# Optimization experiments

Measured on AMD Instinct MI355X. Metric: run time of the kernel, lower is better.

The kernel has to match this reference:

```python
import jax
import jax.numpy as jnp
from jax import lax


D_MODEL = 4096
BATCH = 2
SEQ = 8192
DEPTH = 2

HEAD_DIM = 128
MIX_WIDTH = D_MODEL
A_HEADS = MIX_WIDTH // (2 * HEAD_DIM)
B_HEADS = MIX_WIDTH // (2 * HEAD_DIM)
A_WIDTH = A_HEADS * HEAD_DIM
B_WIDTH = B_HEADS * HEAD_DIM
HGRN_CHUNK = 64
SB_Q_BLOCK = 128
NSA_HEADS = MIX_WIDTH // HEAD_DIM
NSA_KV_HEADS = 4
NSA_GROUP = NSA_HEADS // NSA_KV_HEADS
KV_WIDTH = NSA_KV_HEADS * HEAD_DIM
CMP_LEN = 32
CMP_STRIDE = 16
SLC_LEN = 64
SLC_TOP = 16
WINDOW = 512
NSA_Q_BLOCK = 64
N_MEM = 256
XA_HEADS = 4
XA_WIDTH = XA_HEADS * HEAD_DIM
D_FF = ((8 * D_MODEL // 3 + 255) // 256) * 256
CONV_W = 3
ROPE_THETA = 10000.0
DN_ALPHA = (2 * DEPTH) ** 0.25
DN_BETA = (8 * DEPTH) ** -0.25
N_EVEN = (DEPTH + 1) // 2
N_ODD = DEPTH // 2
LN_EPS = 1e-5
RMS_EPS = 1e-6
NEG_INF = -1e30
FORCE_SCORE = 1e9


def layer_norm(x, g, b):
    xf = x.astype(jnp.float32)
    mu = jnp.mean(xf, axis=-1, keepdims=True)
    var = jnp.mean(jnp.square(xf - mu), axis=-1, keepdims=True)
    y = (xf - mu) * lax.rsqrt(var + LN_EPS) * g.astype(jnp.float32) + b.astype(jnp.float32)
    return y.astype(x.dtype)


def rope(t, pos):
    half = t.shape[-1] // 2
    inv_freq = ROPE_THETA ** (-jnp.arange(half, dtype=jnp.float32) / half)
    ang = pos.astype(jnp.float32)[:, None] * inv_freq[None, :]
    cos = jnp.cos(ang)[None, :, None, :]
    sin = jnp.sin(ang)[None, :, None, :]
    tf = t.astype(jnp.float32)
    t1, t2 = tf[..., :half], tf[..., half:]
    return jnp.concatenate([t1 * cos - t2 * sin, t2 * cos + t1 * sin], axis=-1).astype(t.dtype)


def masked_softmax(s, mask):
    s = jnp.where(mask, s, NEG_INF)
    return jnp.where(mask, jax.nn.softmax(s, axis=-1), 0.0)


def hgrn2_chunked(q, f_logit, i, lb):
    B, S, H, Dk = q.shape
    Dv = i.shape[-1]
    C = HGRN_CHUNK
    NC = S // C
    zf = f_logit.astype(jnp.float32)
    log_f = jnp.log(lb + (1.0 - lb) * jax.nn.sigmoid(zf))
    k = (1.0 - lb) * jax.nn.sigmoid(-zf)

    def chunks(t):
        return t.reshape(B, NC, C, H, t.shape[-1]).transpose(1, 0, 3, 2, 4)

    qc = chunks(q.astype(jnp.float32))
    kc = chunks(k)
    vc = chunks(i.astype(jnp.float32))
    bc = jnp.cumsum(chunks(log_f), axis=3)
    causal = jnp.tril(jnp.ones((C, C), dtype=bool))[:, :, None]

    def step(state, inp):
        q_, k_, v_, b_ = inp
        diff = b_[:, :, :, None, :] - b_[:, :, None, :, :]
        decay = jnp.exp(jnp.where(causal, diff, -jnp.inf))
        scores = jnp.einsum('bhtd,bhtsd->bhts', q_, decay * k_[:, :, None, :, :])
        o = jnp.einsum('bhts,bhsv->bhtv', scores, v_)
        o = o + jnp.einsum('bhtd,bhdv->bhtv', q_ * jnp.exp(b_), state)
        b_last = b_[:, :, -1, :]
        k_dec = k_ * jnp.exp(b_last[:, :, None, :] - b_)
        state = state * jnp.exp(b_last)[..., None] + jnp.einsum('bhsd,bhsv->bhdv', k_dec, v_)
        return state, o

    state0 = jnp.zeros((B, H, Dk, Dv), jnp.float32)
    _, o = lax.scan(step, state0, (qc, kc, vc, bc))
    return o.transpose(1, 0, 3, 2, 4).reshape(B, S, H, Dv)


def stick_breaking_attention(q, k, v):
    B, S, H, Dh = q.shape
    nb = S // SB_Q_BLOCK
    scale = Dh ** -0.5
    key_pos = jnp.arange(S)
    qb = q.reshape(B, nb, SB_Q_BLOCK, H, Dh).transpose(1, 0, 3, 2, 4)

    def block(args):
        q_blk, bi = args
        z = jnp.einsum('bhqd,bshd->bhqs', q_blk, k, preferred_element_type=jnp.float32) * scale
        t = bi * SB_Q_BLOCK + jnp.arange(SB_Q_BLOCK)
        mask = key_pos[None, :] < t[:, None]
        log_1m = jnp.where(mask, jax.nn.log_sigmoid(-z), 0.0)
        rev = lax.cumsum(log_1m, axis=3, reverse=True) - log_1m
        w = jnp.where(mask, jnp.exp(jax.nn.log_sigmoid(z) + rev), 0.0)
        return jnp.einsum('bhqs,bshd->bqhd', w.astype(v.dtype), v)

    out = lax.map(block, (qb, jnp.arange(nb)))
    return out.transpose(1, 0, 2, 3, 4).reshape(B, S, H, Dh)


def hgrn_stickbreak_mixer(h, w_in, lb, norm_w, w_out):
    B, S, _ = h.shape
    proj = h @ w_in
    cuts = [A_WIDTH, 2 * A_WIDTH, 3 * A_WIDTH, 4 * A_WIDTH, 4 * A_WIDTH + B_WIDTH, 4 * A_WIDTH + 2 * B_WIDTH]
    a_q, a_f, a_i, a_g, b_q, b_k, b_v = jnp.split(proj, cuts, axis=-1)

    def heads(t, n):
        return t.reshape(B, S, n, HEAD_DIM)

    o_a = hgrn2_chunked(heads(a_q, A_HEADS), heads(a_f, A_HEADS), heads(a_i, A_HEADS),
                        lb.reshape(A_HEADS, HEAD_DIM))
    gate = jax.nn.silu(heads(a_g, A_HEADS).astype(jnp.float32))
    o_a = o_a * lax.rsqrt(jnp.mean(jnp.square(o_a), axis=-1, keepdims=True) + RMS_EPS) \
        * norm_w.astype(jnp.float32) * gate
    o_b = stick_breaking_attention(heads(b_q, B_HEADS), heads(b_k, B_HEADS), heads(b_v, B_HEADS))
    o = jnp.concatenate([o_a.astype(h.dtype).reshape(B, S, A_WIDTH), o_b.reshape(B, S, B_WIDTH)], axis=-1)
    return o @ w_out


def compress_blocks(t, pos_emb, w1, w2, n_cmp):
    idx = jnp.arange(n_cmp)[:, None] * CMP_STRIDE + jnp.arange(CMP_LEN)[None, :]
    blocks = t[:, idx] + pos_emb[None, None, :, None, :]
    hid = jax.nn.gelu(jnp.einsum('bnlgd,lde->bnge', blocks, w1), approximate=False)
    return jnp.einsum('bnge,ef->bngf', hid, w2)


def nsa_mixer(h, w_in, cmp_pos, cmp_w1, cmp_w2, w_out, pos):
    B, S, _ = h.shape
    G, R, Dh = NSA_KV_HEADS, NSA_GROUP, HEAD_DIM
    scale = Dh ** -0.5
    proj = h @ w_in
    q_w = NSA_HEADS * Dh
    cuts = [q_w + j * KV_WIDTH for j in range(7)]
    q, kc, vc, ks, vs, kw, vw, gl = jnp.split(proj, cuts, axis=-1)
    q = q.reshape(B, S, NSA_HEADS, Dh)
    q_nope = q.reshape(B, S, G, R, Dh)
    q_rot = rope(q, pos).reshape(B, S, G, R, Dh)
    kc, vc, ks, vs, kw, vw = [t.reshape(B, S, G, Dh) for t in (kc, vc, ks, vs, kw, vw)]
    ks = rope(ks, pos)
    kw = rope(kw, pos)
    gates = jax.nn.sigmoid(gl.astype(jnp.float32)).reshape(B, S, G, R, 3)

    n_cmp = (S - CMP_LEN) // CMP_STRIDE + 1
    k_cmp = compress_blocks(kc, cmp_pos[0], cmp_w1[0], cmp_w2[0], n_cmp)
    v_cmp = compress_blocks(vc, cmp_pos[1], cmp_w1[1], cmp_w2[1], n_cmp)
    cmp_start = jnp.arange(n_cmp) * CMP_STRIDE
    cmp_end = cmp_start + CMP_LEN - 1
    n_slc = S // SLC_LEN
    n_top = min(SLC_TOP, n_slc)
    slc_start = jnp.arange(n_slc) * SLC_LEN
    overlap = ((cmp_start[:, None] < slc_start[None, :] + SLC_LEN)
               & (cmp_start[:, None] + CMP_LEN > slc_start[None, :])).astype(jnp.float32)
    k_blocks = ks.reshape(B, n_slc, SLC_LEN, G, Dh).transpose(0, 3, 1, 2, 4)
    v_blocks = vs.reshape(B, n_slc, SLC_LEN, G, Dh).transpose(0, 3, 1, 2, 4)
    b_ix = jnp.arange(B)[:, None, None, None]
    g_ix = jnp.arange(G)[None, :, None, None]
    kw_pad = jnp.pad(kw, ((0, 0), (WINDOW, 0), (0, 0), (0, 0)))
    vw_pad = jnp.pad(vw, ((0, 0), (WINDOW, 0), (0, 0), (0, 0)))
    QB = NSA_Q_BLOCK
    nb = S // QB

    def block(bi):
        q0 = bi * QB
        t = q0 + jnp.arange(QB)
        qr = lax.dynamic_slice_in_dim(q_rot, q0, QB, axis=1)
        qn = lax.dynamic_slice_in_dim(q_nope, q0, QB, axis=1)
        gt = lax.dynamic_slice_in_dim(gates, q0, QB, axis=1)
        s_c = jnp.einsum('bqgrd,bngd->bgrqn', qn, k_cmp, preferred_element_type=jnp.float32) * scale
        p_c = masked_softmax(s_c, cmp_end[None, :] <= t[:, None])
        o_c = jnp.einsum('bgrqn,bngd->bqgrd', p_c.astype(v_cmp.dtype), v_cmp)
        imp = jnp.einsum('bgrqn,nj->bgqj', p_c, overlap)
        cur = t // SLC_LEN
        j = jnp.arange(n_slc)
        forced = (j[None, :] == 0) | (j[None, :] == cur[:, None]) | (j[None, :] == cur[:, None] - 1)
        allowed = j[None, :] * SLC_LEN <= t[:, None]
        score = jnp.where(forced, FORCE_SCORE, jnp.where(allowed, imp, -1.0))
        _, idx = lax.top_k(score, n_top)
        k_sel = k_blocks[b_ix, g_ix, idx]
        v_sel = v_blocks[b_ix, g_ix, idx]
        tok = idx[..., None] * SLC_LEN + jnp.arange(SLC_LEN)
        smask = (tok <= t[None, None, :, None, None]).reshape(B, G, 1, QB, n_top * SLC_LEN)
        s_s = jnp.einsum('bqgrd,bgqkld->bgrqkl', qr, k_sel, preferred_element_type=jnp.float32) * scale
        p_s = masked_softmax(s_s.reshape(B, G, R, QB, n_top * SLC_LEN), smask)
        o_s = jnp.einsum('bgrqkl,bgqkld->bqgrd',
                         p_s.reshape(B, G, R, QB, n_top, SLC_LEN).astype(v_sel.dtype), v_sel)
        kwb = lax.dynamic_slice_in_dim(kw_pad, q0, QB + WINDOW, axis=1)
        vwb = lax.dynamic_slice_in_dim(vw_pad, q0, QB + WINDOW, axis=1)
        kp = q0 - WINDOW + jnp.arange(QB + WINDOW)
        wmask = (kp[None, :] >= 0) & (kp[None, :] <= t[:, None]) & (kp[None, :] > t[:, None] - WINDOW)
        s_w = jnp.einsum('bqgrd,bkgd->bgrqk', qr, kwb, preferred_element_type=jnp.float32) * scale
        p_w = masked_softmax(s_w, wmask)
        o_w = jnp.einsum('bgrqk,bkgd->bqgrd', p_w.astype(vwb.dtype), vwb)
        out = gt[..., 0:1] * o_c + gt[..., 1:2] * o_s + gt[..., 2:3] * o_w
        return out.astype(h.dtype)

    o = lax.map(block, jnp.arange(nb))
    o = o.transpose(1, 0, 2, 3, 4, 5).reshape(B, S, NSA_HEADS * Dh)
    return o @ w_out


def memory_cross_attention(h, mem, w_q, w_kv, w_o):
    B, S, _ = h.shape
    q = (h @ w_q).reshape(B, S, XA_HEADS, HEAD_DIM)
    kv = (mem @ w_kv).reshape(mem.shape[0], mem.shape[1], 2, XA_HEADS, HEAD_DIM)
    k, v = kv[:, :, 0], kv[:, :, 1]
    s = jnp.einsum('bshd,bmhd->bhsm', q, k, preferred_element_type=jnp.float32) * HEAD_DIM ** -0.5
    p = jax.nn.softmax(s, axis=-1)
    o = jnp.einsum('bhsm,bmhd->bshd', p.astype(v.dtype), v).reshape(B, S, XA_WIDTH)
    return o @ w_o


def conv_glu_ffn(h, w_up, conv_w, w_down):
    S = h.shape[1]
    a, u = jnp.split(h @ w_up, 2, axis=-1)
    a_pad = jnp.pad(a, ((0, 0), (CONV_W - 1, 0), (0, 0)))
    c = conv_w[CONV_W - 1] * a
    for tap in range(CONV_W - 1):
        c = c + conv_w[tap] * a_pad[:, tap:tap + S]
    return (jax.nn.gelu(c, approximate=False) * u) @ w_down


def setup_inputs(seed: int = 0) -> dict:
    key = jax.random.key(seed)
    ks = jax.random.split(key, 20)
    D = D_MODEL
    ab_in = 4 * A_WIDTH + 3 * B_WIDTH
    nsa_in = NSA_HEADS * HEAD_DIM + 6 * KV_WIDTH + 3 * NSA_HEADS

    def nrm(k, shape, s):
        return jax.random.normal(k, shape, jnp.float32) * s

    return {
        'x': nrm(ks[0], (BATCH, SEQ, D), 1.0),
        'mem': nrm(ks[1], (BATCH, N_MEM, D), 1.0),
        'ab_w_in': nrm(ks[2], (N_EVEN, D, ab_in), D ** -0.5),
        'hgrn_lb': nrm(ks[3], (N_EVEN + 1, A_WIDTH), 0.1),
        'hgrn_norm_w': 1.0 + nrm(ks[4], (N_EVEN, HEAD_DIM), 0.02),
        'ab_w_out': nrm(ks[5], (N_EVEN, A_WIDTH + B_WIDTH, D), DN_BETA * (A_WIDTH + B_WIDTH) ** -0.5),
        'nsa_w_in': nrm(ks[6], (N_ODD, D, nsa_in), D ** -0.5),
        'nsa_cmp_pos': nrm(ks[7], (N_ODD, 2, CMP_LEN, HEAD_DIM), 0.1),
        'nsa_cmp_w1': nrm(ks[8], (N_ODD, 2, CMP_LEN, HEAD_DIM, HEAD_DIM), (CMP_LEN * HEAD_DIM) ** -0.5),
        'nsa_cmp_w2': nrm(ks[9], (N_ODD, 2, HEAD_DIM, HEAD_DIM), HEAD_DIM ** -0.5),
        'nsa_w_out': nrm(ks[10], (N_ODD, NSA_HEADS * HEAD_DIM, D), DN_BETA * (NSA_HEADS * HEAD_DIM) ** -0.5),
        'xa_w_q': nrm(ks[11], (DEPTH, D, XA_WIDTH), D ** -0.5),
        'xa_w_kv': nrm(ks[12], (DEPTH, D, 2 * XA_WIDTH), D ** -0.5),
        'xa_w_o': nrm(ks[13], (DEPTH, XA_WIDTH, D), DN_BETA * XA_WIDTH ** -0.5),
        'ffn_w_up': nrm(ks[14], (DEPTH, D, 2 * D_FF), D ** -0.5),
        'ffn_conv': nrm(ks[15], (DEPTH, CONV_W, D_FF), CONV_W ** -0.5),
        'ffn_w_down': nrm(ks[16], (DEPTH, D_FF, D), DN_BETA * D_FF ** -0.5),
        'ln_g': 1.0 + nrm(ks[17], (DEPTH, 3, D), 0.02),
        'ln_b': nrm(ks[18], (DEPTH, 3, D), 0.02),
    }


def reference(x, mem, ab_w_in, hgrn_lb, hgrn_norm_w, ab_w_out, nsa_w_in, nsa_cmp_pos, nsa_cmp_w1,
              nsa_cmp_w2, nsa_w_out, xa_w_q, xa_w_kv, xa_w_o, ffn_w_up, ffn_conv, ffn_w_down, ln_g, ln_b):
    S = x.shape[1]
    pos = jnp.arange(S)
    lb_all = jnp.cumsum(jax.nn.softmax(hgrn_lb.astype(jnp.float32), axis=0), axis=0)
    h = x
    for layer in range(DEPTH):
        if layer % 2 == 0:
            e = layer // 2
            mix = hgrn_stickbreak_mixer(h, ab_w_in[e], lb_all[e], hgrn_norm_w[e], ab_w_out[e])
        else:
            o = layer // 2
            mix = nsa_mixer(h, nsa_w_in[o], nsa_cmp_pos[o], nsa_cmp_w1[o], nsa_cmp_w2[o], nsa_w_out[o], pos)
        h = layer_norm(DN_ALPHA * h + mix, ln_g[layer, 0], ln_b[layer, 0])
        h = layer_norm(DN_ALPHA * h + memory_cross_attention(h, mem, xa_w_q[layer], xa_w_kv[layer], xa_w_o[layer]),
                       ln_g[layer, 1], ln_b[layer, 1])
        h = layer_norm(DN_ALPHA * h + conv_glu_ffn(h, ffn_w_up[layer], ffn_conv[layer], ffn_w_down[layer]),
                       ln_g[layer, 2], ln_b[layer, 2])
    return h
```

## Files before the change

### kernel.hip

```cpp
#include <hip/hip_runtime.h>
#include <cstdio>
#include <cstdint>
namespace pg8 {
#define PG8_LAS __attribute__((address_space(3)))
typedef unsigned short bf16_t;
typedef short bf16x8 __attribute__((ext_vector_type(8)));
typedef float f32x4 __attribute__((ext_vector_type(4)));
typedef unsigned u32x4 __attribute__((ext_vector_type(4)));
constexpr int BM = 256, BK = 64, HALF = 128, HTB = HALF * BK * 2  , STAGE_BYTES = 8 * HTB, NXCD = 8, WGM = 8;

__host__ __device__ __forceinline__ int lds_byte(int r, int c) { const int st = (r >> 4) * 2 + (c >> 5), rr = r & 15, cc = c & 31, ob = rr * 64 + cc * 2; return st * 1024 + (ob ^ (((ob >> 9) & 1) << 5)); }
__host__ __device__ __forceinline__ void stage_rc(int b, int& R, int& C) { const int st = b / 1024, sb = b % 1024, swz = sb ^ (((sb >> 9) & 1) << 5); R = (st >> 1) * 16 + swz / 64; C = (st & 1) * 32 + (swz % 64) / 2; }
__host__ __device__ __forceinline__ int perm32(int rho) { const int n = rho >> 4, i = rho & 15; return 8 * (i >> 2) + 4 * n + (i & 3); }

struct Unit { int pm, pn; };
struct Gemm { const bf16_t* A; const bf16_t* Bt; int M, N, K; };

struct StaticOrder {
    int nM, nN, nwg, G, c;
    __host__ __device__ void init(int M, int N, int G_, int c_) { nM = M / BM; nN = N / BM; nwg = nM * nN; G = G_; c = c_; }
    __host__ __device__ bool next(int i, Unit& u) const {
        const long L = (long)i * G + c; if (L >= nwg) return false;
        int wgid = (int)L; { const int q = nwg / NXCD, r = nwg % NXCD, xcd = wgid % NXCD, off = wgid / NXCD; wgid = (xcd < r ? xcd * (q + 1) : r * (q + 1) + (xcd - r) * q) + off; }
        const int nig = WGM * nN, gid = wgid / nig, fm = gid * WGM, gsz = (nM - fm) < WGM ? (nM - fm) : WGM;
        u.pm = fm + ((wgid % nig) % gsz); u.pn = (wgid % nig) / gsz; return true;
    }
    __device__ __forceinline__ void a_ready(const Unit&) const {}
    __device__ __forceinline__ void done(const Unit&) const {}
};

__device__ __forceinline__ unsigned cvt_pk_bf16(float lo, float hi) { unsigned r; asm volatile("v_cvt_pk_bf16_f32 %0, %1, %2" : "=v"(r) : "v"(lo), "v"(hi)); return r; }
typedef float f32x2 __attribute__((ext_vector_type(2)));
__device__ __forceinline__ f32x2 gelu_pk(f32x2 v) {
    const f32x2 av = __builtin_elementwise_abs(v), d = av * 0.2316418882f + 1.0f;
    f32x2 t; t.x = __builtin_amdgcn_rcpf(d.x); t.y = __builtin_amdgcn_rcpf(d.y);
    f32x2 q = t * 0.5307027145f + (-0.7265760135f); q = q * t + 0.7107068705f; q = q * t + (-0.142248368f); q = q * t + 0.127414796f; q = q * t;
    const f32x2 s = (v * v) * (-0.72134752044f);
    f32x2 e; e.x = __builtin_amdgcn_exp2f(s.x); e.y = __builtin_amdgcn_exp2f(s.y);
    const f32x2 m = v * (q * e), r = v - m;
    f32x2 o; o.x = v.x < 0.f ? m.x : r.x; o.y = v.y < 0.f ? m.y : r.y; return o;
}

template <int ACT  > struct EpiBf16 {
    static constexpr bool PERM = true, AFTER_DRAIN = false; static_assert(ACT == 0 || ACT == 1, "EpiBf16: ACT is 0 (none) or 1 (gelu_pk)");
    bf16_t* O; int ldc; const float* bias; int split_cols; size_t split_stride; float scale0;
    __device__ __forceinline__ void operator()(const f32x4 (&acc)[2][2][4][2], const Unit& u, int wr, int wc, int fr, int fq) const {
        const int row0 = u.pm * BM + wr * 64 + fr; int colt = u.pn * BM; bf16_t* base = O;
        float sc = 1.f; if (split_cols) { const int t = colt / split_cols; base += (size_t)t * split_stride; colt -= t * split_cols; if (t == 0) sc = scale0; }
        const int col0 = colt + wc * 32 + 8 * fq, bcol0 = u.pn * BM + wc * 32 + 8 * fq;
        f32x4 bv[2][2];
#pragma unroll
        for (int bj = 0; bj < 2; ++bj)
#pragma unroll
            for (int n = 0; n < 2; ++n) bv[bj][n] = bias ? *(const f32x4*)(bias + bcol0 + bj * HALF + 4 * n) : (f32x4){0.f, 0.f, 0.f, 0.f};
#pragma unroll
        for (int ai = 0; ai < 2; ++ai)
#pragma unroll
            for (int m = 0; m < 4; ++m) { bf16_t* rowp = base + (size_t)(row0 + ai * HALF + m * 16) * ldc + col0;
#pragma unroll
                for (int bj = 0; bj < 2; ++bj) { f32x4 v0 = acc[ai][bj][m][0] + bv[bj][0], v1 = acc[ai][bj][m][1] + bv[bj][1];
                    if (ACT == 1) { f32x2 a = gelu_pk((f32x2){v0[0], v0[1]}), b = gelu_pk((f32x2){v0[2], v0[3]}), c = gelu_pk((f32x2){v1[0], v1[1]}), d = gelu_pk((f32x2){v1[2], v1[3]});
                        v0 = (f32x4){a.x, a.y, b.x, b.y}; v1 = (f32x4){c.x, c.y, d.x, d.y}; }
                    v0 = v0 * sc; v1 = v1 * sc; u32x4 w; w.x = cvt_pk_bf16(v0[0], v0[1]); w.y = cvt_pk_bf16(v0[2], v0[3]); w.z = cvt_pk_bf16(v1[0], v1[1]); w.w = cvt_pk_bf16(v1[2], v1[3]);
                    *(u32x4*)(rowp + bj * HALF) = w; } }
    }
};


struct EpiRes {
    static constexpr bool PERM = false, AFTER_DRAIN = false;
    float* Y; const float* res; int ldc; float alpha;
    __device__ __forceinline__ void operator()(const f32x4 (&acc)[2][2][4][2], const Unit& u, int wr, int wc, int fr, int fq) const {
        const int row0 = u.pm * BM + wr * 64 + fr, col0 = u.pn * BM + wc * 32 + 4 * fq;
#pragma unroll
        for (int ai = 0; ai < 2; ++ai)
#pragma unroll
            for (int m = 0; m < 4; ++m) { const size_t off = (size_t)(row0 + ai * HALF + m * 16) * ldc + col0;
#pragma unroll
                for (int bj = 0; bj < 2; ++bj)
#pragma unroll
                    for (int n = 0; n < 2; ++n) { const f32x4 r = *(const f32x4*)(res + off + bj * HALF + n * 16);
                        *(f32x4*)(Y + off + bj * HALF + n * 16) = r * alpha + acc[ai][bj][m][n]; } }
    }
};
struct RangeOrder {
    int nM, nN, ntot, c0, nw, c;
    __host__ __device__ void init(int M, int N, int c0_, int nw_, int c_) { nM = M / BM; nN = N / BM; ntot = nM * nN; c0 = c0_; nw = nw_; c = c_; }
    __host__ __device__ bool next(int i, Unit& u) const {
        if (c < c0 || c >= c0 + nw) return false;
        const int L = i * nw + (c - c0); if (L >= ntot) return false;
        u.pm = L / nN; u.pn = L % nN; return true;
    }
    __device__ __forceinline__ void a_ready(const Unit&) const {}
    __device__ __forceinline__ void done(const Unit&) const {}
};
template <class Epi, class Sched, bool ALIGN_EPI = false, bool SP2 = false>
__device__ __forceinline__ void gemm_phase(PG8_LAS unsigned char* lds, const Gemm g, const Sched& S, const Epi& E) {
    int tid_l = threadIdx.x; asm volatile("" : "+v"(tid_l)); const int tid = tid_l, wid = __builtin_amdgcn_readfirstlane(tid >> 6), lane = tid & 63, wr = wid >> 2, wc = wid & 3, fr = lane & 15, fq = lane >> 4;
    const int K = g.K, nt = K / BK;
    unsigned voffA[2], voffB[2];
#pragma unroll
    for (int i = 0; i < 2; ++i) { int R, C; stage_rc(tid * 16 + i * 8192, R, C); const int Rb = Epi::PERM ? ((R & ~31) + perm32(R & 31)) : R;
        voffA[i] = (unsigned)(R * K + C) * 2u; voffB[i] = (unsigned)(Rb * K + C) * 2u; }
    const size_t kstep = (size_t)(BK * 2);
    const size_t hstep = (size_t)HALF * K * 2;
    const size_t tstep = 2 * hstep;
    const unsigned ldsw = (unsigned)wid * 1024u;
    const int aoff = lds_byte(wr * 64 + fr, fq * 8), boff = lds_byte(wc * 32 + fr, fq * 8);
#define PG8_SA(b, h) (((b) * 2 + (h)) * HTB)
#define PG8_SB(b, h) ((4 + (b) * 2 + (h)) * HTB)
#define PG8_STAGE(bufoff, gbase, voff) do { _Pragma("unroll") for (int _i = 0; _i < 2; ++_i) \
        __builtin_amdgcn_global_load_lds((const unsigned*)((const char*)(gbase) + (voff)[_i]), (PG8_LAS unsigned*)(lds + (bufoff) + ldsw + _i * 8192), 16, 0, 0); } while (0)
#define PG8_LDA(dst, b, h) do { _Pragma("unroll") for (int m = 0; m < 4; ++m) _Pragma("unroll") for (int k = 0; k < 2; ++k) dst[m][k] = *(const PG8_LAS bf16x8*)(lds + PG8_SA(b, h) + aoff + m * 2048 + k * 1024); } while (0)
#define PG8_LDB(dst, b, h) do { _Pragma("unroll") for (int n = 0; n < 2; ++n) _Pragma("unroll") for (int k = 0; k < 2; ++k) dst[n][k] = *(const PG8_LAS bf16x8*)(lds + PG8_SB(b, h) + boff + n * 2048 + k * 1024); } while (0)
#define PG8_MMA(ai, bj, At, Bt) do { __builtin_amdgcn_s_setprio(1); _Pragma("unroll") for (int m = 0; m < 4; ++m) _Pragma("unroll") for (int n = 0; n < 2; ++n) _Pragma("unroll") for (int k = 0; k < 2; ++k) \
        acc[ai][bj][m][n] = __builtin_amdgcn_mfma_f32_16x16x32_bf16(Bt[n][k], At[m][k], acc[ai][bj][m][n], 0, 0, 0); __builtin_amdgcn_s_setprio(0); } while (0)
#define PG8_WAIT_V(n) asm volatile("s_waitcnt vmcnt(" #n ")" ::: "memory")
#define PG8_WAIT_L(n) asm volatile("s_waitcnt lgkmcnt(" #n ")" ::: "memory")
#define PG8_BAR __builtin_amdgcn_s_barrier()
#define PG8_SCHED __builtin_amdgcn_sched_barrier(0)
    Unit cur, nxt; int ui = 0;
    if (!S.next(0, cur)) return;
    f32x4 acc[2][2][4][2];
#pragma unroll
    for (int a = 0; a < 2; ++a)
#pragma unroll
        for (int b = 0; b < 2; ++b)
#pragma unroll
            for (int m = 0; m < 4; ++m)
#pragma unroll
                for (int n = 0; n < 2; ++n) acc[a][b][m][n] = (f32x4){0.f, 0.f, 0.f, 0.f};
    bf16x8 At[4][2], B0[2][2], B1[2][2];
    const char* cA = (const char*)g.A + (size_t)cur.pm * tstep; const char* cB = (const char*)g.Bt + (size_t)cur.pn * tstep;
    S.a_ready(cur);
    if constexpr (SP2) {
        PG8_STAGE(PG8_SB(0, 0), cB, voffB); PG8_STAGE(PG8_SB(0, 1), cB + hstep, voffB); PG8_STAGE(PG8_SA(0, 0), cA, voffA); PG8_STAGE(PG8_SA(0, 1), cA + hstep, voffA);
        if (wr == 1) PG8_BAR;
        PG8_WAIT_V(2); PG8_BAR;
        PG8_STAGE(PG8_SB(1, 0), cB + kstep, voffB); PG8_STAGE(PG8_SA(1, 0), cA + kstep, voffA); PG8_STAGE(PG8_SB(1, 1), cB + hstep + kstep, voffB);
        PG8_WAIT_V(6); PG8_BAR;
    } else {
        PG8_STAGE(PG8_SB(0, 0), cB, voffB); PG8_STAGE(PG8_SA(0, 0), cA, voffA); PG8_STAGE(PG8_SB(0, 1), cB + hstep, voffB); PG8_STAGE(PG8_SA(0, 1), cA + hstep, voffA);
        if (wr == 1) PG8_BAR;
        PG8_WAIT_V(4); PG8_BAR;
        PG8_STAGE(PG8_SB(1, 0), cB + kstep, voffB); PG8_STAGE(PG8_SA(1, 0), cA + kstep, voffA); PG8_STAGE(PG8_SB(1, 1), cB + hstep + kstep, voffB);
        PG8_WAIT_V(6); PG8_BAR;
    }
    for (;;) {
        const bool has_next = S.next(ui + 1, nxt);
        const char* nA = has_next ? (const char*)g.A + (size_t)nxt.pm * tstep : cA; const char* nB = has_next ? (const char*)g.Bt + (size_t)nxt.pn * tstep : cB;
        for (int t = 0; t < nt; t += 2) {
            const bool last = (t == nt - 2);
            const char* a1 = cA + (size_t)(t + 1) * kstep;
            const char* a2 = last ? nA : cA + (size_t)(t + 2) * kstep; const char* b2 = last ? nB : cB + (size_t)(t + 2) * kstep;
            const char* a3 = a2 + kstep; const char* b3 = b2 + kstep;
            if (last && has_next) S.a_ready(nxt);
            if constexpr (SP2) {
            PG8_LDB(B0, 0, 0); PG8_LDB(B1, 0, 1); PG8_SCHED; PG8_LDA(At, 0, 0); PG8_STAGE(PG8_SA(1, 1), a1 + hstep, voffA);
            PG8_WAIT_V(8); PG8_WAIT_L(0); PG8_BAR; PG8_MMA(0, 0, At, B0); PG8_MMA(0, 1, At, B1); PG8_BAR; PG8_SCHED;
            PG8_LDA(At, 0, 1); PG8_STAGE(PG8_SB(0, 0), b2, voffB); PG8_STAGE(PG8_SB(0, 1), b2 + hstep, voffB); PG8_STAGE(PG8_SA(0, 0), a2, voffA);
            PG8_WAIT_V(8); PG8_WAIT_L(0); PG8_BAR; PG8_MMA(1, 0, At, B0); PG8_MMA(1, 1, At, B1); PG8_BAR; PG8_SCHED;
            PG8_LDB(B0, 1, 0); PG8_LDB(B1, 1, 1); PG8_SCHED; PG8_LDA(At, 1, 0); PG8_STAGE(PG8_SA(0, 1), a2 + hstep, voffA);
            PG8_WAIT_V(8); PG8_WAIT_L(0); PG8_BAR; PG8_MMA(0, 0, At, B0); PG8_MMA(0, 1, At, B1); PG8_BAR; PG8_SCHED;
            PG8_LDA(At, 1, 1); PG8_STAGE(PG8_SB(1, 0), b3, voffB); PG8_STAGE(PG8_SB(1, 1), b3 + hstep, voffB); PG8_STAGE(PG8_SA(1, 0), a3, voffA);
            PG8_WAIT_V(8); PG8_WAIT_L(0); PG8_BAR; PG8_MMA(1, 0, At, B0); PG8_MMA(1, 1, At, B1); PG8_BAR; PG8_SCHED;
            } else {
            PG8_LDB(B0, 0, 0); PG8_SCHED; PG8_LDA(At, 0, 0); PG8_STAGE(PG8_SA(1, 1), a1 + hstep, voffA);
            PG8_WAIT_L(8); PG8_BAR; PG8_WAIT_L(0); PG8_MMA(0, 0, At, B0); PG8_BAR; PG8_SCHED;
            PG8_LDB(B1, 0, 1); PG8_STAGE(PG8_SB(0, 0), b2, voffB);
            PG8_BAR; PG8_WAIT_L(0); PG8_MMA(0, 1, At, B1); PG8_BAR;
            PG8_LDA(At, 0, 1); PG8_STAGE(PG8_SA(0, 0), a2, voffA);
            PG8_BAR; PG8_WAIT_L(0); PG8_MMA(1, 0, At, B0); PG8_BAR; PG8_SCHED;
            PG8_STAGE(PG8_SB(0, 1), b2 + hstep, voffB);
            PG8_WAIT_V(6); PG8_BAR; PG8_MMA(1, 1, At, B1); PG8_BAR;
            PG8_LDB(B0, 1, 0); PG8_SCHED; PG8_LDA(At, 1, 0); PG8_STAGE(PG8_SA(0, 1), a2 + hstep, voffA);
            PG8_WAIT_L(8); PG8_BAR; PG8_WAIT_L(0); PG8_MMA(0, 0, At, B0); PG8_BAR; PG8_SCHED;
            PG8_LDB(B1, 1, 1); PG8_STAGE(PG8_SB(1, 0), b3, voffB);
            PG8_BAR; PG8_WAIT_L(0); PG8_MMA(0, 1, At, B1); PG8_BAR;
            PG8_LDA(At, 1, 1); PG8_STAGE(PG8_SA(1, 0), a3, voffA);
            PG8_BAR; PG8_WAIT_L(0); PG8_MMA(1, 0, At, B0); PG8_BAR; PG8_SCHED;
            PG8_STAGE(PG8_SB(1, 1), b3 + hstep, voffB);
            PG8_WAIT_V(6); PG8_BAR; PG8_MMA(1, 1, At, B1); PG8_BAR;
            }
        }
        if constexpr (ALIGN_EPI) { if (wr == 0) PG8_BAR; }
        if constexpr (!Epi::AFTER_DRAIN) { E(acc, cur, wr, wc, fr, fq); S.done(cur); }
        if (!has_next) break;
#pragma unroll
        for (int a = 0; a < 2; ++a)
#pragma unroll
            for (int b = 0; b < 2; ++b)
#pragma unroll
                for (int m = 0; m < 4; ++m)
#pragma unroll
                    for (int n = 0; n < 2; ++n) acc[a][b][m][n] = (f32x4){0.f, 0.f, 0.f, 0.f};
        cur = nxt; cA = nA; cB = nB; ++ui;
        if constexpr (ALIGN_EPI) { if (wr == 1) PG8_BAR; }
    }
    PG8_WAIT_V(0);
    if constexpr (!ALIGN_EPI) { if (wr == 0) PG8_BAR; }
    PG8_BAR;
    if constexpr (Epi::AFTER_DRAIN) { E.fused(acc, cur, wr, wc, fr, fq, lds, wid, lane); S.done(cur); }
#undef PG8_SA
#undef PG8_SB
#undef PG8_STAGE
#undef PG8_LDA
#undef PG8_LDB
#undef PG8_MMA
#undef PG8_WAIT_V
#undef PG8_WAIT_L
#undef PG8_BAR
#undef PG8_SCHED
}
}

#ifndef PG8_SP2
#define PG8_SP2 true
#endif
#ifndef PG8_ALIGN
#define PG8_ALIGN true
#endif
constexpr int NWAVES = 8, NTHR = 512;
constexpr int BATCH = 2, SEQ = 8192, DM = 4096, MTOK = BATCH * SEQ;
constexpr int HD = 128;
constexpr int A_HEADS = 16, B_HEADS = 16, A_W = 2048, B_W = 2048, AB_IN = 4 * A_W + 3 * B_W;
constexpr int NSA_H = 32, NSA_G = 4, NSA_R = 8, KVW = 512, NSA_IN = 4096 + 6 * KVW + 96, NSA_INP = 7424;
constexpr int NCMP = 511, NCMPP = 512, NSLC = 128, NTOP = 16, WINDOW = 512;
constexpr int NMEM = 256, XH = 4, XW = 512;
constexpr int DFF = 11008, DFF2 = 22016;
constexpr float LN_EPS = 1e-5f, RMS_EPS = 1e-6f;
constexpr float DN_ALPHA = 1.41421356237309515f;
constexpr size_t MiB = (size_t)1 << 20;
constexpr size_t WS_CTL = 0, CTL_ZERO_BYTES = 1 * MiB;
constexpr size_t WS_W_ABIN = 1 * MiB;
constexpr size_t WS_W_ABOUT = WS_W_ABIN + 112 * MiB;
constexpr size_t WS_W_NSAIN = WS_W_ABOUT + 32 * MiB;
constexpr size_t WS_W_NSAOUT = WS_W_NSAIN + 58 * MiB;
constexpr size_t WS_W_XQ = WS_W_NSAOUT + 32 * MiB;
constexpr size_t WS_W_XKV = WS_W_XQ + 8 * MiB;
constexpr size_t WS_W_XO = WS_W_XKV + 16 * MiB;
constexpr size_t WS_W_UP = WS_W_XO + 8 * MiB;
constexpr size_t WS_W_DOWN = WS_W_UP + 344 * MiB;
constexpr size_t WS_W_C1 = WS_W_DOWN + 172 * MiB;
constexpr size_t WS_W_C2 = WS_W_C1 + 2 * MiB;
constexpr size_t WS_MEMB = WS_W_C2 + 1 * MiB;
constexpr size_t WS_HB = WS_MEMB + 4 * MiB;
constexpr size_t WS_Y = WS_HB + 128 * MiB;
constexpr size_t WS_BIG = WS_Y + 256 * MiB;
constexpr size_t WS_G = WS_BIG + 688 * MiB;
constexpr size_t WS_O = WS_G + 344 * MiB;
constexpr size_t WS_MISC = WS_O + 128 * MiB;
constexpr size_t WS_END = WS_MISC + 64 * MiB;
constexpr size_t WS_XQ = WS_MISC;
constexpr size_t WS_XO = WS_MISC + 16 * MiB;
constexpr size_t WS_XKV = WS_MISC + 32 * MiB;
constexpr size_t WS_LB = WS_MISC + 34 * MiB;
constexpr size_t WS_PROJ0 = WS_BIG;
constexpr size_t WS_SPREV = WS_BIG + 448 * MiB;
constexpr size_t WS_QT = WS_G;
constexpr size_t WS_OINTRA = WS_G + 64 * MiB;
constexpr size_t WS_DEC = WS_G + 192 * MiB;
constexpr size_t WS_DS = WS_Y;
constexpr size_t WS_PROJ1 = WS_BIG;
constexpr size_t WS_QROT = WS_BIG + 232 * MiB;
constexpr size_t WS_KSROT = WS_BIG + 360 * MiB;
constexpr size_t WS_KWROT = WS_BIG + 376 * MiB;
constexpr size_t WS_KCMP = WS_BIG + 392 * MiB;
constexpr size_t WS_VCMP = WS_BIG + 393 * MiB;
constexpr size_t WS_OVL = WS_BIG + 394 * MiB;
constexpr size_t WS_SEL = WS_BIG + 395 * MiB;
constexpr size_t WS_IMP = WS_Y;
constexpr size_t WS_O32 = WS_G;
static_assert(WS_SPREV + 128 * MiB <= WS_G && WS_DEC + 2 * MiB <= WS_O && WS_SEL + MiB <= WS_G, "ws map");
constexpr int CW_TMO = 0, CW_CODE = 1;
constexpr int CW_BAR = 4096;
constexpr int RING_OFF = 0, RING_BYTES = 131072;
constexpr int LDSCTL_OFF = RING_BYTES, MISC_OFF = LDSCTL_OFF + 320;
constexpr int LDS_BYTES = 147456;
static_assert(MISC_OFF + 128 <= LDS_BYTES, "LDS map");

#define GAS __attribute__((address_space(1)))
#define LAS __attribute__((address_space(3)))
typedef unsigned short bf16;
typedef unsigned v4u __attribute__((ext_vector_type(4)));
typedef unsigned v2u __attribute__((ext_vector_type(2)));
typedef float f32x4 __attribute__((ext_vector_type(4)));
typedef float f32x2 __attribute__((ext_vector_type(2)));
typedef float f32x16 __attribute__((ext_vector_type(16)));
typedef short bf16x8 __attribute__((ext_vector_type(8)));
typedef short s16x4 __attribute__((ext_vector_type(4)));
typedef GAS unsigned gu32;
#define RLX_AGENT __ATOMIC_RELAXED, __HIP_MEMORY_SCOPE_AGENT
#define LDS_WAIT() asm volatile("s_waitcnt lgkmcnt(0)" ::: "memory")
#define VM_WAIT() asm volatile("s_waitcnt vmcnt(0)" ::: "memory")
#define SBAR() __builtin_amdgcn_sched_barrier(0)
__device__ __forceinline__ unsigned f2bf(float f) { unsigned u = __builtin_bit_cast(unsigned, f); return (u + 0x7fffu + ((u >> 16) & 1u)) >> 16; }
__device__ __forceinline__ unsigned pk2(float lo, float hi) { return f2bf(lo) | (f2bf(hi) << 16); }
__device__ __forceinline__ float bf2f(unsigned short b) { return __builtin_bit_cast(float, (unsigned)b << 16); }
__device__ __forceinline__ float bflo(unsigned w) { return __builtin_bit_cast(float, w << 16); }
__device__ __forceinline__ float bfhi(unsigned w) { return __builtin_bit_cast(float, w & 0xffff0000u); }
__device__ __forceinline__ unsigned cvtpk(float lo, float hi) { unsigned r; asm volatile("v_cvt_pk_bf16_f32 %0, %1, %2" : "=v"(r) : "v"(lo), "v"(hi)); return r; }
__device__ __forceinline__ float wave_sum(float v) {
#pragma unroll
    for (int o = 1; o < 64; o <<= 1) v += __shfl_xor(v, o);
    return v;
}
__device__ __forceinline__ float sigmoidf_(float x) { return __builtin_amdgcn_rcpf(1.f + __builtin_amdgcn_exp2f(-1.4426950408889634f * x)); }
__device__ __forceinline__ float gelu1(float v) { pg8::f32x2 r = pg8::gelu_pk((pg8::f32x2){v, 0.f}); return r.x; }
#define XB_TMO      128
#define XB_XCNT(j)  (256  + 64 * (j))
#define XB_XSUB(j)  (1280 + 64 * (j))
#define XB_XGEN(j)  (2304 + 64 * (j))
#define XB_TOP      3328
#define XB_TOPGEN   3392
#define XCD_BAR_WORDS 3456
#define XB_SPIN_CAP (1u << 18)
#define LAS __attribute__((address_space(3)))

__device__ __forceinline__ unsigned xb_ld(unsigned* p)              { return __hip_atomic_load(p, __ATOMIC_RELAXED, __HIP_MEMORY_SCOPE_AGENT); }
__device__ __forceinline__ unsigned xb_add(unsigned* p, unsigned v) { return __hip_atomic_fetch_add(p, v, __ATOMIC_RELAXED, __HIP_MEMORY_SCOPE_AGENT); }
__device__ __forceinline__ unsigned xb_xcc_id() { return (unsigned)__builtin_amdgcn_s_getreg((3 << 11) | 20) & 0xFu; }
#define XB_SPIN(cond, bar) do { unsigned _sp = 0; while (cond) { __builtin_amdgcn_s_sleep(1); \
    if ((++_sp & 255u) == 0u) { if (xb_ld(&(bar)[XB_TMO])) break; if (_sp > XB_SPIN_CAP) { atomicAdd(&(bar)[XB_TMO], 1u); break; } } } } while (0)

struct XcdBarrier {
    unsigned* bar; unsigned x;
    volatile LAS unsigned* st;
};

__device__ __forceinline__ XcdBarrier xcd_barrier_post(unsigned* bar, volatile LAS unsigned* st) {
    XcdBarrier b; b.bar = bar; b.x = xb_xcc_id(); b.st = st;
    if (threadIdx.x == 0) (void)xb_add(&bar[XB_XCNT(b.x)], 1u);
    return b;
}
__device__ __forceinline__ void xcd_barrier_complete(unsigned* bar, unsigned x, unsigned& nloc, unsigned& nx) {
    const unsigned G = gridDim.x * gridDim.y * gridDim.z;
    unsigned sum, cnt, mine, sp = 0u;
    for (;;) {
        sum = 0u; cnt = 0u; mine = 0u;
#pragma unroll
        for (unsigned j = 0; j < 16; ++j) { const unsigned c = xb_ld(&bar[XB_XCNT(j)]); sum += c; cnt += (c > 0u) ? 1u : 0u; mine = (j == x) ? c : mine; }
        if (sum == G) break;
        __builtin_amdgcn_s_sleep(1);
        if ((++sp & 255u) == 0u) { if (xb_ld(&bar[XB_TMO])) break; if (sp > XB_SPIN_CAP) { atomicAdd(&bar[XB_TMO], 1u); break; } }
    }
    nloc = mine > 0u ? mine : 1u; nx = cnt > 0u ? cnt : 1u;
}

__device__ __forceinline__ void xcd_barrier(const XcdBarrier& b) {
    asm volatile("s_waitcnt vmcnt(0)" ::: "memory");
    __syncthreads();
    if (threadIdx.x == 0) {
        unsigned* bar = b.bar;
        __builtin_amdgcn_s_waitcnt(0);
        unsigned nloc = b.st[0], nx = b.st[1];
        if (nloc == 0u) { xcd_barrier_complete(bar, b.x, nloc, nx); b.st[0] = nloc; b.st[1] = nx; }
        const unsigned old = xb_add(&bar[XB_XSUB(b.x)], 1u);
        const unsigned gen = old / nloc;
        if (old + 1u == (gen + 1u) * nloc) {
            __builtin_amdgcn_fence(__ATOMIC_RELEASE, "agent");
            asm volatile("s_waitcnt vmcnt(0)" ::: "memory");
            const unsigned og = xb_add(&bar[XB_TOP], 1u);
            const unsigned tg = og / nx;
            if (og + 1u == (tg + 1u) * nx) xb_add(&bar[XB_TOPGEN], 1u);
            else XB_SPIN(xb_ld(&bar[XB_TOPGEN]) == tg, bar);
            __builtin_amdgcn_fence(__ATOMIC_ACQUIRE, "agent");
            xb_add(&bar[XB_XGEN(b.x)], 1u);
            asm volatile("s_waitcnt vmcnt(0)" ::: "memory");
        } else {
            XB_SPIN(xb_ld(&bar[XB_XGEN(b.x)]) == gen, bar);
            __builtin_amdgcn_fence(__ATOMIC_ACQUIRE, "agent");
            asm volatile("s_waitcnt vmcnt(0)" ::: "memory");
        }
    }
    __syncthreads();
}


constexpr int ATT_D = 128, KVBLK = 64;
constexpr int SHM_V = KVBLK * ATT_D * 2, SHM_K = KVBLK * ATT_D * 2;
constexpr int ATT_K_OFF = 0, ATT_V_OFF = SHM_K, ATT_WS_OFF = SHM_K + SHM_V;
constexpr int ATT_X_OFF = ATT_WS_OFF + NWAVES * 256;
#define KSWZ(row, colB) ((row) * 256 + ((colB) ^ (((row) & 7) << 4)))
__device__ __forceinline__ int crow(int r, int hi) { return (r & 3) + 8 * (r >> 2) + 4 * hi; }
__device__ __forceinline__ int v_st(int k, int c) { const int kk = (k & ~0xC) | ((k & 4) << 1) | ((k & 8) >> 1); return ((kk >> 3) * 4 + (c >> 5)) * 512 + ((kk & 7) * 32 + (c & 31)) * 2; }
__device__ __forceinline__ int v_rd_base(int lane) { return ((lane & 3) << 3) | (((lane >> 2) & 3) << 6) | (((lane >> 4) & 1) << 5) | (((lane >> 5) & 1) << 8); }
constexpr int v_rd_off(int d0, int ks, int half) { return d0 * 512 + ks * 4096 + half * 2048; }
template <int OFF> __device__ __forceinline__ s16x4 tr_read(int vb) {
  s16x4 r; asm volatile("ds_read_b64_tr_b16 %0, %1 offset:%2" : "=&v"(r) : "v"(vb), "i"(OFF) : "memory"); return r;
}
__device__ __forceinline__ void qkt(f32x16& p0, f32x16& p1, const LAS char* Ks, const bf16x8* qr, int r32, int hi) {
  p0 = f32x16{}; p1 = f32x16{};
#pragma unroll
  for (int d0 = 0; d0 < 8; ++d0) { const int cb = (d0 * 16 + hi * 8) * 2;
    const bf16x8 b0 = *(const LAS bf16x8*)(Ks + KSWZ(r32, cb));
    const bf16x8 b1 = *(const LAS bf16x8*)(Ks + KSWZ(32 + r32, cb));
    p0 = __builtin_amdgcn_mfma_f32_32x32x16_bf16(b0, qr[d0], p0, 0, 0, 0);
    p1 = __builtin_amdgcn_mfma_f32_32x32x16_bf16(b1, qr[d0], p1, 0, 0, 0); }
}
__device__ __forceinline__ void pack_p(const f32x16& p0, const f32x16& p1, bf16x8& pa0, bf16x8& pa1, bf16x8& pa2, bf16x8& pa3) {
#define PK4(P, BASE, OUT) do { unsigned a0 = cvtpk(P[BASE + 0], P[BASE + 1]), a1 = cvtpk(P[BASE + 2], P[BASE + 3]);   \
    unsigned b0 = cvtpk(P[BASE + 4], P[BASE + 5]), b1 = cvtpk(P[BASE + 6], P[BASE + 7]);                              \
    auto r0 = __builtin_amdgcn_permlane32_swap(a0, b0, false, false); auto r1 = __builtin_amdgcn_permlane32_swap(a1, b1, false, false); \
    v4u w = {r0[0], r1[0], r0[1], r1[1]}; OUT = __builtin_bit_cast(bf16x8, w); } while (0)
  PK4(p0, 0, pa0); PK4(p0, 8, pa1); PK4(p1, 0, pa2); PK4(p1, 8, pa3);
#undef PK4
}
template <int D0> __device__ __forceinline__ void pv_one(f32x16& od, int vb, bf16x8 pa0, bf16x8 pa1, bf16x8 pa2, bf16x8 pa3) {
  const s16x4 l0 = tr_read<v_rd_off(D0, 0, 0)>(vb), h0 = tr_read<v_rd_off(D0, 0, 1)>(vb), l1 = tr_read<v_rd_off(D0, 1, 0)>(vb), h1 = tr_read<v_rd_off(D0, 1, 1)>(vb);
  const s16x4 l2 = tr_read<v_rd_off(D0, 2, 0)>(vb), h2 = tr_read<v_rd_off(D0, 2, 1)>(vb), l3 = tr_read<v_rd_off(D0, 3, 0)>(vb), h3 = tr_read<v_rd_off(D0, 3, 1)>(vb);
  asm volatile("s_waitcnt lgkmcnt(0)" ::: "memory"); SBAR();
#define PKV(L, H) (bf16x8){L[0], L[1], L[2], L[3], H[0], H[1], H[2], H[3]}
  od = __builtin_amdgcn_mfma_f32_32x32x16_bf16(pa0, PKV(l0, h0), od, 0, 0, 0);
  od = __builtin_amdgcn_mfma_f32_32x32x16_bf16(pa1, PKV(l1, h1), od, 0, 0, 0);
  od = __builtin_amdgcn_mfma_f32_32x32x16_bf16(pa2, PKV(l2, h2), od, 0, 0, 0);
  od = __builtin_amdgcn_mfma_f32_32x32x16_bf16(pa3, PKV(l3, h3), od, 0, 0, 0);
#undef PKV
}
__device__ __forceinline__ void pv_d0(f32x16* o, int vb, bf16x8 pa0, bf16x8 pa1, bf16x8 pa2, bf16x8 pa3) {
  pv_one<0>(o[0], vb, pa0, pa1, pa2, pa3); pv_one<1>(o[1], vb, pa0, pa1, pa2, pa3); pv_one<2>(o[2], vb, pa0, pa1, pa2, pa3); pv_one<3>(o[3], vb, pa0, pa1, pa2, pa3);
}
struct KVStage { bf16x8 ks0, ks1, vs0, vs1; };
__device__ __forceinline__ void kv_load(KVStage& s, const bf16* Kh, const bf16* Vh, long ldk, long ldv, int k0, int sr, int sc) {
  s.ks0 = *(const bf16x8*)(Kh + (long)(k0 + sr) * ldk + sc); s.ks1 = *(const bf16x8*)(Kh + (long)(k0 + 32 + sr) * ldk + sc);
  s.vs0 = *(const bf16x8*)(Vh + (long)(k0 + sr) * ldv + sc); s.vs1 = *(const bf16x8*)(Vh + (long)(k0 + 32 + sr) * ldv + sc);
}
__device__ __forceinline__ void kv_write(const KVStage& s, LAS char* lds, int sr, int sc) {
  *(LAS bf16x8*)(lds + ATT_V_OFF + v_st(sr, sc)) = s.vs0; *(LAS bf16x8*)(lds + ATT_V_OFF + v_st(32 + sr, sc)) = s.vs1;
  *(LAS bf16x8*)(lds + ATT_K_OFF + KSWZ(sr, sc * 2)) = s.ks0; *(LAS bf16x8*)(lds + ATT_K_OFF + KSWZ(32 + sr, sc * 2)) = s.ks1;
}
__device__ __forceinline__ void rescale_o(f32x16* o, float a, LAS float* al_l, int r32, int hi) {
  if (__any(a < 1.f)) { if (hi == 0) al_l[r32] = a; LDS_WAIT();
#pragma unroll
    for (int r = 0; r < 16; ++r) { const float f = al_l[crow(r, hi)];
#pragma unroll
      for (int d = 0; d < 4; ++d) o[d][r] *= f; }
    LDS_WAIT(); }
}
constexpr float ATT_SCALE = 0.088388347648318440f, ATT_C = ATT_SCALE * 1.4426950408889634f, ATT_THR = 8.f;
template <bool MASKED>
__device__ __forceinline__ void softmax_tile(f32x16& p0, f32x16& p1, unsigned vm0, unsigned vm1, float& m_reg, float& l_reg, float& alpha) {
  if (MASKED) {
#pragma unroll
    for (int r = 0; r < 16; ++r) { p0[r] = ((vm0 >> r) & 1u) ? p0[r] : -1e30f; p1[r] = ((vm1 >> r) & 1u) ? p1[r] : -1e30f; }
  }
  float pmax = p0[0];
#pragma unroll
  for (int r = 1; r < 16; ++r) pmax = fmaxf(pmax, p0[r]);
#pragma unroll
  for (int r = 0; r < 16; ++r) pmax = fmaxf(pmax, p1[r]);
  { auto rr = __builtin_amdgcn_permlane32_swap(__float_as_uint(pmax), __float_as_uint(pmax), false, false);
    pmax = fmaxf(__uint_as_float(rr[0]), __uint_as_float(rr[1])); }
  float mn;
  if (__all(pmax - m_reg <= ATT_THR / ATT_SCALE)) { mn = m_reg; alpha = 1.f; }
  else { mn = fmaxf(m_reg, pmax); alpha = __builtin_amdgcn_exp2f((m_reg - mn) * ATT_C); m_reg = mn; }
  const float mnC = -mn * ATT_C;
#pragma unroll
  for (int r = 0; r < 16; ++r) { p0[r] = __builtin_amdgcn_exp2f(fmaf(p0[r], ATT_C, mnC)); p1[r] = __builtin_amdgcn_exp2f(fmaf(p1[r], ATT_C, mnC)); }
  if (MASKED) {
#pragma unroll
    for (int r = 0; r < 16; ++r) { p0[r] = ((vm0 >> r) & 1u) ? p0[r] : 0.f; p1[r] = ((vm1 >> r) & 1u) ? p1[r] : 0.f; }
  }
  float ps = 0.f;
#pragma unroll
  for (int r = 0; r < 16; ++r) ps += p0[r] + p1[r];
  { auto rr = __builtin_amdgcn_permlane32_swap(__float_as_uint(ps), __float_as_uint(ps), false, false);
    ps = __uint_as_float(rr[0]) + __uint_as_float(rr[1]); }
  l_reg = l_reg * alpha + ps;
}
__device__ __forceinline__ void load_q(bf16x8* qr, const bf16* Qw) {
#pragma unroll
  for (int d0 = 0; d0 < 8; ++d0) qr[d0] = *(const bf16x8*)(Qw + d0 * 16);
}

struct Frame {
    LAS unsigned char* lds;
    unsigned char* ws;
    int tid, lane, wave, G, bid;
    __device__ __forceinline__ void fresh() { int t = threadIdx.x; asm volatile("" : "+v"(t)); tid = t; lane = t & 63; wave = __builtin_amdgcn_readfirstlane(t >> 6);
        int g_ = gridDim.x, b_ = blockIdx.x; asm volatile("" : "+s"(g_), "+s"(b_)); G = g_; bid = b_; }
};
struct Args { const float* in[19]; float* out; unsigned char* ws; int ph_lo, ph_hi; };
enum { IN_X = 0, IN_MEM, IN_AB_W_IN, IN_HGRN_LB, IN_HGRN_NW, IN_AB_W_OUT, IN_NSA_W_IN, IN_NSA_CMP_POS, IN_NSA_CMP_W1, IN_NSA_CMP_W2, IN_NSA_W_OUT,
       IN_XA_WQ, IN_XA_WKV, IN_XA_WO, IN_FFN_UP, IN_FFN_CONV, IN_FFN_DOWN, IN_LN_G, IN_LN_B };

__device__ __forceinline__ void p0_transpose_item(const float* W, int K, int N, bf16* WT, LAS float* scr, int item, int lane) {
    const int nblk = N / 32, kb = item / nblk, nb = item % nblk, k0 = 64 * kb, n0 = 32 * nb;
#pragma unroll 8
    for (int i = 0; i < 32; ++i) { const int kk = 2 * i + (lane >> 5); scr[kk * 33 + (lane & 31)] = W[(size_t)(k0 + kk) * N + n0 + (lane & 31)]; }
    LDS_WAIT(); asm volatile("" ::: "memory");
    const int c = lane & 7;
#pragma unroll
    for (int j = 0; j < 4; ++j) { const int n = (lane >> 3) + 8 * j; const LAS float* s = scr + (8 * c) * 33 + n;
        v4u o; o.x = pk2(s[0 * 33], s[1 * 33]); o.y = pk2(s[2 * 33], s[3 * 33]); o.z = pk2(s[4 * 33], s[5 * 33]); o.w = pk2(s[6 * 33], s[7 * 33]);
        *(GAS v4u*)(WT + (size_t)(n0 + n) * K + k0 + 8 * c) = o; }
    LDS_WAIT(); asm volatile("" ::: "memory");
}
__device__ __forceinline__ void transpose_mat(Frame& F, const float* W, int K, int N, bf16* WT) {
    LAS float* scr = (LAS float*)(F.lds + RING_OFF + F.wave * 16384);
    const int gw = F.bid * NWAVES + F.wave, NGW = F.G * NWAVES;
    const int nitems = (K / 64) * (N / 32);
    for (int it = gw; it < nitems; it += NGW) p0_transpose_item(W, K, N, WT, scr, it, F.lane);
}
__device__ __forceinline__ void cvt_flat(Frame& F, const float* src, bf16* dst, long n8) {
    for (long i = (long)F.bid * NTHR + F.tid; i < n8; i += (long)F.G * NTHR) {
        const f32x4 a = *(const f32x4*)(src + i * 8), b = *(const f32x4*)(src + i * 8 + 4);
        v4u o; o.x = pk2(a.x, a.y); o.y = pk2(a.z, a.w); o.z = pk2(b.x, b.y); o.w = pk2(b.z, b.w);
        *(v4u*)(dst + i * 8) = o; }
}
__device__ __forceinline__ void p0_prologue(Frame& F, const Args& A) {
    unsigned char* ws = F.ws;
    transpose_mat(F, A.in[IN_AB_W_IN], DM, AB_IN, (bf16*)(ws + WS_W_ABIN));
    transpose_mat(F, A.in[IN_AB_W_OUT], DM, DM, (bf16*)(ws + WS_W_ABOUT));
    transpose_mat(F, A.in[IN_NSA_W_IN], DM, NSA_IN, (bf16*)(ws + WS_W_NSAIN));
    transpose_mat(F, A.in[IN_NSA_W_OUT], DM, DM, (bf16*)(ws + WS_W_NSAOUT));
    for (int l = 0; l < 2; ++l) {
        transpose_mat(F, A.in[IN_XA_WQ] + (size_t)l * DM * XW, DM, XW, (bf16*)(ws + WS_W_XQ) + (size_t)l * XW * DM);
        transpose_mat(F, A.in[IN_XA_WKV] + (size_t)l * DM * 2 * XW, DM, 2 * XW, (bf16*)(ws + WS_W_XKV) + (size_t)l * 2 * XW * DM);
        transpose_mat(F, A.in[IN_XA_WO] + (size_t)l * XW * DM, XW, DM, (bf16*)(ws + WS_W_XO) + (size_t)l * DM * XW);
        transpose_mat(F, A.in[IN_FFN_UP] + (size_t)l * DM * DFF2, DM, DFF2, (bf16*)(ws + WS_W_UP) + (size_t)l * DFF2 * DM);
        transpose_mat(F, A.in[IN_FFN_DOWN] + (size_t)l * DFF * DM, DFF, DM, (bf16*)(ws + WS_W_DOWN) + (size_t)l * DM * DFF);
        transpose_mat(F, A.in[IN_NSA_CMP_W1] + (size_t)l * 32 * HD * HD, 32 * HD, HD, (bf16*)(ws + WS_W_C1) + (size_t)l * HD * 32 * HD);
        transpose_mat(F, A.in[IN_NSA_CMP_W2] + (size_t)l * HD * HD, HD, HD, (bf16*)(ws + WS_W_C2) + (size_t)l * HD * HD);
    }
    cvt_flat(F, A.in[IN_X], (bf16*)(ws + WS_HB), (long)MTOK * DM / 8);
    cvt_flat(F, A.in[IN_MEM], (bf16*)(ws + WS_MEMB), (long)BATCH * NMEM * DM / 8);
    { v4u z = {0u, 0u, 0u, 0u}; v4u* p = (v4u*)((bf16*)(ws + WS_W_NSAIN) + (size_t)NSA_IN * DM); const long n = (long)(NSA_INP - NSA_IN) * DM / 8;
      for (long i = (long)F.bid * NTHR + F.tid; i < n; i += (long)F.G * NTHR) p[i] = z; }
    { const float* lbp = A.in[IN_HGRN_LB]; float* lbo = (float*)(ws + WS_LB);
      for (int i = F.bid * NTHR + F.tid; i < A_W; i += F.G * NTHR) { const float a = lbp[i], b = lbp[A_W + i], m = fmaxf(a, b), ea = __expf(a - m), eb = __expf(b - m); lbo[i] = ea / (ea + eb); } }
}

__device__ __forceinline__ void ln_phase(Frame& F, const float* Y, const float* g, const float* b, float* h32, bf16* hb) {
    const int gw = F.bid * NWAVES + F.wave, NGW = F.G * NWAVES;
    for (int m = gw; m < MTOK; m += NGW) {
        const f32x4* yr = (const f32x4*)(Y + (size_t)m * DM) + F.lane;
        f32x4 v[16]; float s = 0.f;
#pragma unroll
        for (int j = 0; j < 16; ++j) { v[j] = yr[64 * j]; s += (v[j].x + v[j].y) + (v[j].z + v[j].w); }
        const float mean = wave_sum(s) * (1.f / DM); float s2 = 0.f;
#pragma unroll
        for (int j = 0; j < 16; ++j) { v[j] = v[j] - mean; s2 += (v[j].x * v[j].x + v[j].y * v[j].y) + (v[j].z * v[j].z + v[j].w * v[j].w); }
        const float rstd = 1.f / sqrtf(wave_sum(s2) * (1.f / DM) + LN_EPS);
        f32x4* o4 = (f32x4*)(h32 + (size_t)m * DM) + F.lane; v2u* o2 = (v2u*)(hb + (size_t)m * DM) + F.lane;
        const f32x4* g4 = (const f32x4*)g + F.lane; const f32x4* b4 = (const f32x4*)b + F.lane;
#pragma unroll
        for (int j = 0; j < 16; ++j) { const f32x4 r = v[j] * rstd * g4[64 * j] + b4[64 * j]; o4[64 * j] = r; v2u w; w.x = pk2(r.x, r.y); w.y = pk2(r.z, r.w); o2[64 * j] = w; }
    }
}

__device__ __forceinline__ void convglu_phase(Frame& F, const bf16* UP, const float* cw, bf16* Gm) {
    constexpr int NCG = DFF / 8, RB = 16, NRB = MTOK / RB;
    const long nitems = (long)NCG * NRB;
    for (long it = (long)F.bid * NTHR + F.tid; it < nitems; it += (long)F.G * NTHR) {
        const int cg = (int)(it % NCG), rb = (int)(it / NCG), c0 = cg * 8, t0 = rb * RB;
        float w0[8], w1[8], w2[8];
#pragma unroll
        for (int j = 0; j < 8; ++j) { w0[j] = cw[c0 + j]; w1[j] = cw[DFF + c0 + j]; w2[j] = cw[2 * DFF + c0 + j]; }
        float am2[8], am1[8];
        if ((t0 & (SEQ - 1)) == 0) {
#pragma unroll
            for (int j = 0; j < 8; ++j) { am2[j] = 0.f; am1[j] = 0.f; }
        } else {
            const v4u x2 = *(const v4u*)(UP + (size_t)(t0 - 2) * DFF2 + c0), x1 = *(const v4u*)(UP + (size_t)(t0 - 1) * DFF2 + c0);
            am2[0] = bflo(x2.x); am2[1] = bfhi(x2.x); am2[2] = bflo(x2.y); am2[3] = bfhi(x2.y); am2[4] = bflo(x2.z); am2[5] = bfhi(x2.z); am2[6] = bflo(x2.w); am2[7] = bfhi(x2.w);
            am1[0] = bflo(x1.x); am1[1] = bfhi(x1.x); am1[2] = bflo(x1.y); am1[3] = bfhi(x1.y); am1[4] = bflo(x1.z); am1[5] = bfhi(x1.z); am1[6] = bflo(x1.w); am1[7] = bfhi(x1.w);
        }
#pragma unroll 4
        for (int r = 0; r < RB; ++r) {
            const size_t row = (size_t)(t0 + r);
            const v4u xa = *(const v4u*)(UP + row * DFF2 + c0), xu = *(const v4u*)(UP + row * DFF2 + DFF + c0);
            float a[8], u[8];
            a[0] = bflo(xa.x); a[1] = bfhi(xa.x); a[2] = bflo(xa.y); a[3] = bfhi(xa.y); a[4] = bflo(xa.z); a[5] = bfhi(xa.z); a[6] = bflo(xa.w); a[7] = bfhi(xa.w);
            u[0] = bflo(xu.x); u[1] = bfhi(xu.x); u[2] = bflo(xu.y); u[3] = bfhi(xu.y); u[4] = bflo(xu.z); u[5] = bfhi(xu.z); u[6] = bflo(xu.w); u[7] = bfhi(xu.w);
            float o[8];
#pragma unroll
            for (int j = 0; j < 8; j += 2) {
                const float c0v = w2[j] * a[j] + w1[j] * am1[j] + w0[j] * am2[j], c1v = w2[j + 1] * a[j + 1] + w1[j + 1] * am1[j + 1] + w0[j + 1] * am2[j + 1];
                const pg8::f32x2 gg = pg8::gelu_pk((pg8::f32x2){c0v, c1v}); o[j] = gg.x * u[j]; o[j + 1] = gg.y * u[j + 1]; }
            v4u w; w.x = pk2(o[0], o[1]); w.y = pk2(o[2], o[3]); w.z = pk2(o[4], o[5]); w.w = pk2(o[6], o[7]);
            *(v4u*)(Gm + row * DFF + c0) = w;
#pragma unroll
            for (int j = 0; j < 8; ++j) { am2[j] = am1[j]; am1[j] = a[j]; }
        }
    }
}

__device__ __forceinline__ void xattn_phase(Frame& F, const bf16* XQ, const bf16* XKV, bf16* XO) {
    const int tid = F.tid, wid = F.wave, lane = F.lane, r32 = lane & 31, hi = lane >> 5;
    LAS char* lds = (LAS char*)F.lds;
    LAS float* wsc = (LAS float*)(lds + ATT_WS_OFF + wid * 256);
    const int sr = tid >> 4, sc = (tid & 15) * 8;
    const int vb0 = (int)(uintptr_t)(lds + ATT_V_OFF) + v_rd_base(lane);
    constexpr int NU = (MTOK / 256) * XH;
    for (int u = F.bid; u < NU; u += F.G) {
        const int head = u % XH, rbk = u / XH, row0 = rbk * 256, b = row0 / SEQ;
        const bf16* Kh = XKV + (size_t)b * NMEM * 2 * XW + head * HD; const bf16* Vh = Kh + XW;
        bf16x8 qr[8]; load_q(qr, XQ + (size_t)(row0 + wid * 32 + r32) * XW + head * HD + hi * 8);
        float m_reg = -1e30f, l_reg = 0.f; f32x16 o[4] = {};
        KVStage st; kv_load(st, Kh, Vh, 2 * XW, 2 * XW, 0, sr, sc);
        for (int j = 0; j < NMEM / KVBLK; ++j) {
            VM_WAIT(); __syncthreads(); kv_write(st, lds, sr, sc); LDS_WAIT(); __syncthreads();
            if (j + 1 < NMEM / KVBLK) kv_load(st, Kh, Vh, 2 * XW, 2 * XW, (j + 1) * KVBLK, sr, sc);
            f32x16 p0, p1; qkt(p0, p1, lds + ATT_K_OFF, qr, r32, hi);
            float alpha; softmax_tile<false>(p0, p1, 0u, 0u, m_reg, l_reg, alpha);
            rescale_o(o, alpha, wsc, r32, hi);
            bf16x8 pa0, pa1, pa2, pa3; pack_p(p0, p1, pa0, pa1, pa2, pa3);
            pv_d0(o, vb0, pa0, pa1, pa2, pa3);
        }
        if (hi == 0) wsc[32 + r32] = l_reg; LDS_WAIT();
        bf16* Ow = XO + (size_t)(row0 + wid * 32) * XW + head * HD;
#pragma unroll
        for (int r = 0; r < 16; ++r) { const int orow = crow(r, hi); const float rl = __builtin_amdgcn_rcpf(wsc[32 + orow]);
#pragma unroll
            for (int d0 = 0; d0 < 4; ++d0) Ow[(size_t)orow * XW + d0 * 32 + r32] = (bf16)f2bf(o[d0][r] * rl); }
        LDS_WAIT();
    }
}

template <int K>
__device__ __forceinline__ f32x4 mma_tile(const LAS char* A, int lda, const LAS char* B, int ldb, int fr, int fq) {
    f32x4 acc = {0.f, 0.f, 0.f, 0.f};
#pragma unroll
    for (int k0 = 0; k0 < K; k0 += 32) {
        const bf16x8 a = *(const LAS bf16x8*)(A + fr * lda + (k0 + 8 * fq) * 2);
        const bf16x8 b = *(const LAS bf16x8*)(B + fr * ldb + (k0 + 8 * fq) * 2);
        acc = __builtin_amdgcn_mfma_f32_16x16x32_bf16(a, b, acc, 0, 0, 0);
    }
    return acc;
}
constexpr int HG_CH = 64, HG_NC = SEQ / HG_CH, HG_ITEMS = BATCH * A_HEADS * HG_NC;
constexpr int HG_QT = 0, HG_KT = 17408, HG_KH = 34816, HG_VT = 53248, HG_PT = 71680, HG_SEG = 80896;
constexpr int HG_SP = 17408, HG_OT = 52224;
__device__ __forceinline__ void hgrn_phase_a(Frame& F, const bf16* P0, const float* lbv, bf16* QTg, float* OINTRA, float* DS, float* DEC) {
    LAS char* lds = (LAS char*)F.lds;
    const int tid = F.tid, wid = F.wave, lane = F.lane, fr = lane & 15, fq = lane >> 4;
    const int d = tid & 127, sq = tid >> 7;
    for (int it = F.bid; it < HG_ITEMS; it += F.G) {
        const int c = it % HG_NC, bh = it / HG_NC, h = bh % A_HEADS, b = bh / A_HEADS;
        const size_t row0 = (size_t)b * SEQ + (size_t)c * HG_CH;
        const float lb = lbv[h * HD + d], omlb = 1.f - lb;
        float cum[16], kk[16];
        { float run = 0.f;
#pragma unroll
          for (int j = 0; j < 16; ++j) { const float z = bf2f(P0[(row0 + 16 * sq + j) * AB_IN + A_W + h * HD + d]); const float sg = sigmoidf_(z);
              run += __logf(lb + omlb * sg); cum[j] = run; kk[j] = omlb * (1.f - sg); }
          ((LAS float*)(lds + HG_SEG))[sq * 128 + d] = run; }
        LDS_WAIT(); __syncthreads();
        float base = 0.f, total = 0.f;
#pragma unroll
        for (int q = 0; q < 4; ++q) { const float sgm = ((LAS float*)(lds + HG_SEG))[q * 128 + d]; total += sgm; if (q < sq) base += sgm; }
        unsigned kh[8], vt[8];
#pragma unroll
        for (int j = 0; j < 16; j += 2) {
            float e[2][3]; unsigned short vr[2];
#pragma unroll
            for (int jj = 0; jj < 2; ++jj) { const int s = 16 * sq + j + jj; const float bb = base + cum[j + jj];
                const float q = bf2f(P0[(row0 + s) * AB_IN + h * HD + d]); vr[jj] = P0[(row0 + s) * AB_IN + 2 * A_W + h * HD + d];
                const float qt = q * __expf(bb), kt = kk[j + jj] * __expf(-bb), kht = kk[j + jj] * __expf(total - bb);
                const unsigned short qb16 = (unsigned short)f2bf(qt);
                *(LAS unsigned short*)(lds + HG_QT + s * 272 + d * 2) = qb16; QTg[(row0 + s) * A_W + h * HD + d] = qb16;
                *(LAS unsigned short*)(lds + HG_KT + s * 272 + d * 2) = (unsigned short)f2bf(kt);
                e[jj][0] = kht; }
            kh[j >> 1] = pk2(e[0][0], e[1][0]); vt[j >> 1] = (unsigned)vr[0] | ((unsigned)vr[1] << 16);
        }
        { LAS v4u* pk = (LAS v4u*)(lds + HG_KH + d * 144 + sq * 32); pk[0] = (v4u){kh[0], kh[1], kh[2], kh[3]}; pk[1] = (v4u){kh[4], kh[5], kh[6], kh[7]};
          LAS v4u* pv = (LAS v4u*)(lds + HG_VT + d * 144 + sq * 32); pv[0] = (v4u){vt[0], vt[1], vt[2], vt[3]}; pv[1] = (v4u){vt[4], vt[5], vt[6], vt[7]}; }
        if (sq == 3) DEC[(size_t)it * HD + d] = __expf(total);
        LDS_WAIT(); __syncthreads();
#pragma unroll
        for (int k = 0; k < 2; ++k) { const int tau = 2 * wid + k, ti = tau >> 2, si = tau & 3;
            f32x4 acc = {0.f, 0.f, 0.f, 0.f};
            if (si <= ti) acc = mma_tile<128>(lds + HG_QT + ti * 16 * 272, 272, lds + HG_KT + si * 16 * 272, 272, fr, fq);
#pragma unroll
            for (int i = 0; i < 4; ++i) { const int t = 16 * ti + 4 * fq + i, s = 16 * si + fr; const float v = (s <= t) ? acc[i] : 0.f;
                *(LAS unsigned short*)(lds + HG_PT + t * 144 + s * 2) = (unsigned short)f2bf(v); } }
        LDS_WAIT(); __syncthreads();
#pragma unroll
        for (int k = 0; k < 4; ++k) { const int tau = wid + 8 * k, ti = tau >> 3, vi = tau & 7;
            const f32x4 acc = mma_tile<64>(lds + HG_PT + ti * 16 * 144, 144, lds + HG_VT + vi * 16 * 144, 144, fr, fq);
#pragma unroll
            for (int i = 0; i < 4; ++i) OINTRA[(row0 + 16 * ti + 4 * fq + i) * A_W + h * HD + 16 * vi + fr] = acc[i]; }
#pragma unroll
        for (int k = 0; k < 8; ++k) { const int tau = wid + 8 * k, vi = tau >> 3, ki = tau & 7;
            const f32x4 acc = mma_tile<64>(lds + HG_VT + vi * 16 * 144, 144, lds + HG_KH + ki * 16 * 144, 144, fr, fq);
#pragma unroll
            for (int i = 0; i < 4; ++i) DS[((size_t)it * HD + 16 * vi + 4 * fq + i) * HD + 16 * ki + fr] = acc[i]; }
        LDS_WAIT(); __syncthreads();
    }
}
__device__ __forceinline__ void hgrn_phase_b(Frame& F, const float* DS, const float* DEC, bf16* SPREV) {
    const int tid = F.tid, dvl = tid >> 5, dk4 = (tid & 31) * 4;
    for (int item = F.bid; item < BATCH * A_HEADS * 8; item += F.G) {
        const int sl = item & 7, bh = item >> 3, dv = sl * 16 + dvl;
        f32x4 S = {0.f, 0.f, 0.f, 0.f};
        for (int c0 = 0; c0 < HG_NC; c0 += 8) {
            f32x4 ds[8], dc[8];
#pragma unroll
            for (int k = 0; k < 8; ++k) { const size_t it = (size_t)bh * HG_NC + c0 + k; ds[k] = *(const f32x4*)(DS + (it * HD + dv) * HD + dk4); dc[k] = *(const f32x4*)(DEC + it * HD + dk4); }
#pragma unroll
            for (int k = 0; k < 8; ++k) { const size_t it = (size_t)bh * HG_NC + c0 + k;
                v2u w; w.x = pk2(S.x, S.y); w.y = pk2(S.z, S.w); *(v2u*)(SPREV + (it * HD + dv) * HD + dk4) = w;
                S = S * dc[k] + ds[k]; }
        }
    }
}
__device__ __forceinline__ void hgrn_phase_c(Frame& F, const bf16* P0, const bf16* QTg, const float* OINTRA, const bf16* SPREV, const float* nw, bf16* Ob) {
    LAS char* lds = (LAS char*)F.lds;
    const int tid = F.tid, wid = F.wave, lane = F.lane, fr = lane & 15, fq = lane >> 4;
    for (int it = F.bid; it < HG_ITEMS; it += F.G) {
        const int c = it % HG_NC, bh = it / HG_NC, h = bh % A_HEADS, b = bh / A_HEADS;
        const size_t row0 = (size_t)b * SEQ + (size_t)c * HG_CH;
        { const int s = tid >> 3, ch = (tid & 7) * 16; const bf16* src = QTg + (row0 + s) * A_W + h * HD + ch;
          const v4u x0 = *(const v4u*)src, x1 = *(const v4u*)(src + 8); LAS v4u* dst = (LAS v4u*)(lds + HG_QT + s * 272 + ch * 2); dst[0] = x0; dst[1] = x1; }
        { const int dv = tid >> 2, ch = (tid & 3) * 32; const bf16* src = SPREV + ((size_t)it * HD + dv) * HD + ch;
          const v4u x0 = *(const v4u*)src, x1 = *(const v4u*)(src + 8), x2 = *(const v4u*)(src + 16), x3 = *(const v4u*)(src + 24);
          LAS v4u* dst = (LAS v4u*)(lds + HG_SP + dv * 272 + ch * 2); dst[0] = x0; dst[1] = x1; dst[2] = x2; dst[3] = x3; }
        LDS_WAIT(); __syncthreads();
#pragma unroll
        for (int k = 0; k < 4; ++k) { const int tau = wid + 8 * k, ti = tau >> 3, vi = tau & 7;
            const f32x4 acc = mma_tile<128>(lds + HG_QT + ti * 16 * 272, 272, lds + HG_SP + vi * 16 * 272, 272, fr, fq);
#pragma unroll
            for (int i = 0; i < 4; ++i) { const int t = 16 * ti + 4 * fq + i, dv = 16 * vi + fr;
                *(LAS float*)(lds + HG_OT + (t * 132 + dv) * 4) = acc[i] + OINTRA[(row0 + t) * A_W + h * HD + dv]; } }
        LDS_WAIT(); __syncthreads();
#pragma unroll
        for (int k = 0; k < 8; ++k) { const int t = wid * 8 + k;
            const float v0 = *(LAS float*)(lds + HG_OT + (t * 132 + lane) * 4), v1 = *(LAS float*)(lds + HG_OT + (t * 132 + 64 + lane) * 4);
            const float ss = wave_sum(v0 * v0 + v1 * v1); const float r = 1.f / sqrtf(ss * (1.f / HD) + RMS_EPS);
            const float g0 = bf2f(P0[(row0 + t) * AB_IN + 3 * A_W + h * HD + lane]), g1 = bf2f(P0[(row0 + t) * AB_IN + 3 * A_W + h * HD + 64 + lane]);
            Ob[(row0 + t) * DM + h * HD + lane] = (bf16)f2bf(v0 * r * nw[lane] * g0 * sigmoidf_(g0));
            Ob[(row0 + t) * DM + h * HD + 64 + lane] = (bf16)f2bf(v1 * r * nw[64 + lane] * g1 * sigmoidf_(g1)); }
        LDS_WAIT(); __syncthreads();
    }
}

__device__ __forceinline__ void sb_phase(Frame& F, const bf16* P0, bf16* Ob) {
    const int tid = F.tid, wid = F.wave, lane = F.lane, r32 = lane & 31, hi = lane >> 5;
    LAS char* lds = (LAS char*)F.lds;
    const int sr = tid >> 4, sc = (tid & 15) * 8;
    const int vb0 = (int)(uintptr_t)(lds + ATT_V_OFF) + v_rd_base(lane);
    constexpr int NQB = SEQ / 256, NU = BATCH * B_HEADS * NQB;
    for (int rd = 0; ; ++rd) {
        const int idx = (rd & 1) ? rd * F.G + (F.G - 1 - F.bid) : rd * F.G + F.bid;
        if (rd * F.G >= NU) break;
        if (idx >= NU) continue;
        const int qb = NQB - 1 - idx / (BATCH * B_HEADS), bh = idx % (BATCH * B_HEADS), head = bh % B_HEADS, b = bh / B_HEADS;
        const size_t rowb = (size_t)b * SEQ; const int q0 = qb * 256;
        const bf16* Kh = P0 + rowb * AB_IN + 4 * A_W + B_W + head * HD; const bf16* Vh = Kh + B_W;
        const int tw0 = q0 + wid * 32, t = tw0 + r32;
        bf16x8 qr[8]; load_q(qr, P0 + (rowb + t) * AB_IN + 4 * A_W + head * HD + hi * 8);
        float R = 0.f; f32x16 o[4] = {};
        const int jtop = (q0 + 254) >> 6;
        KVStage st;
        for (int j = jtop; j >= 0; --j) {
            kv_load(st, Kh, Vh, AB_IN, AB_IN, j * KVBLK, sr, sc); VM_WAIT(); __syncthreads(); kv_write(st, lds, sr, sc); LDS_WAIT(); __syncthreads();
            const int k0 = j * KVBLK;
            if (k0 < tw0 + 31) {
                f32x16 p0, p1; qkt(p0, p1, lds + ATT_K_OFF, qr, r32, hi);
                const bool need_mask = (k0 + 63 >= tw0);
                float L0[16], L1[16];
#pragma unroll
                for (int r = 0; r < 16; ++r) {
                    const float z0 = p0[r] * ATT_C, z1 = p1[r] * ATT_C;
                    float l0 = -(fmaxf(z0, 0.f) + __builtin_amdgcn_logf(1.f + __builtin_amdgcn_exp2f(-fabsf(z0))));
                    float l1 = -(fmaxf(z1, 0.f) + __builtin_amdgcn_logf(1.f + __builtin_amdgcn_exp2f(-fabsf(z1))));
                    if (need_mask) { if (k0 + crow(r, hi) >= t) l0 = 0.f; if (k0 + 32 + crow(r, hi) >= t) l1 = 0.f; }
                    L0[r] = l0; L1[r] = l1; p0[r] = z0 + l0; p1[r] = z1 + l1;
                }
                SBAR();
                float Sg[16];
#pragma unroll
                for (int gi = 0; gi < 4; ++gi) {
                    const float a = (L0[4 * gi] + L0[4 * gi + 1]) + (L0[4 * gi + 2] + L0[4 * gi + 3]), c = (L1[4 * gi] + L1[4 * gi + 1]) + (L1[4 * gi + 2] + L1[4 * gi + 3]);
                    auto ra = __builtin_amdgcn_permlane32_swap(__float_as_uint(a), __float_as_uint(a), false, false);
                    auto rc = __builtin_amdgcn_permlane32_swap(__float_as_uint(c), __float_as_uint(c), false, false);
                    Sg[2 * gi] = __uint_as_float(ra[0]); Sg[2 * gi + 1] = __uint_as_float(ra[1]); Sg[8 + 2 * gi] = __uint_as_float(rc[0]); Sg[8 + 2 * gi + 1] = __uint_as_float(rc[1]);
                }
                float run = R;
#pragma unroll
                for (int s = 15; s >= 0; --s) { const float tt = run; run += Sg[s]; Sg[s] = tt; }
                const float Rn = run;
                SBAR();
#pragma unroll
                for (int gi = 0; gi < 4; ++gi) {
                    float base0 = hi ? Sg[2 * gi + 1] : Sg[2 * gi], base1 = hi ? Sg[8 + 2 * gi + 1] : Sg[8 + 2 * gi];
                    float r3 = base0, r2 = r3 + L0[4 * gi + 3], r1 = r2 + L0[4 * gi + 2], r0 = r1 + L0[4 * gi + 1];
                    p0[4 * gi + 3] = __builtin_amdgcn_exp2f(p0[4 * gi + 3] + r3); p0[4 * gi + 2] = __builtin_amdgcn_exp2f(p0[4 * gi + 2] + r2);
                    p0[4 * gi + 1] = __builtin_amdgcn_exp2f(p0[4 * gi + 1] + r1); p0[4 * gi + 0] = __builtin_amdgcn_exp2f(p0[4 * gi + 0] + r0);
                    r3 = base1; r2 = r3 + L1[4 * gi + 3]; r1 = r2 + L1[4 * gi + 2]; r0 = r1 + L1[4 * gi + 1];
                    p1[4 * gi + 3] = __builtin_amdgcn_exp2f(p1[4 * gi + 3] + r3); p1[4 * gi + 2] = __builtin_amdgcn_exp2f(p1[4 * gi + 2] + r2);
                    p1[4 * gi + 1] = __builtin_amdgcn_exp2f(p1[4 * gi + 1] + r1); p1[4 * gi + 0] = __builtin_amdgcn_exp2f(p1[4 * gi + 0] + r0);
                }
                R = Rn;
                if (need_mask) {
#pragma unroll
                    for (int r = 0; r < 16; ++r) { if (k0 + crow(r, hi) >= t) p0[r] = 0.f; if (k0 + 32 + crow(r, hi) >= t) p1[r] = 0.f; }
                }
                bf16x8 pa0, pa1, pa2, pa3; pack_p(p0, p1, pa0, pa1, pa2, pa3);
                pv_d0(o, vb0, pa0, pa1, pa2, pa3);
            }
        }
        bf16* Ow = Ob + (rowb + tw0) * DM + A_W + head * HD;
#pragma unroll
        for (int r = 0; r < 16; ++r) { const int orow = crow(r, hi);
#pragma unroll
            for (int d0 = 0; d0 < 4; ++d0) Ow[(size_t)orow * DM + d0 * 32 + r32] = (bf16)f2bf(o[d0][r]); }
    }
}

constexpr int P1_KC = 4096, P1_VC = 4608, P1_KS = 5120, P1_VS = 5632, P1_KW = 6144, P1_VW = 6656, P1_GL = 7168;
__device__ __forceinline__ void nsa_rope_phase(Frame& F, const bf16* P1, bf16* QROT, bf16* KSROT, bf16* KWROT, bf16* OVL) {
    const int gw = F.bid * NWAVES + F.wave, NGW = F.G * NWAVES, lane = F.lane;
    const float inv_freq = powf(10000.0f, -(float)lane * (1.0f / 64.0f));
    for (int m = gw; m < MTOK; m += NGW) {
        const int t = m & (SEQ - 1);
        float sn, cs; sincosf((float)t * inv_freq, &sn, &cs);
        const bf16* row = P1 + (size_t)m * NSA_INP;
        for (int hh = 0; hh < 40; ++hh) {
            const bf16* src; bf16* dst;
            if (hh < 32) { src = row + hh * HD; dst = QROT + (size_t)m * DM + hh * HD; }
            else if (hh < 36) { src = row + P1_KS + (hh - 32) * HD; dst = KSROT + (size_t)m * KVW + (hh - 32) * HD; }
            else { src = row + P1_KW + (hh - 36) * HD; dst = KWROT + (size_t)m * KVW + (hh - 36) * HD; }
            const float x1 = bf2f(src[lane]), x2 = bf2f(src[64 + lane]);
            dst[lane] = (bf16)f2bf(x1 * cs - x2 * sn); dst[64 + lane] = (bf16)f2bf(x2 * cs + x1 * sn);
        }
    }
    for (int i = F.bid * NTHR + F.tid; i < NCMPP * NSLC; i += F.G * NTHR) { const int n = i / NSLC, j = i % NSLC;
        OVL[i] = (n < NCMP && n >= 4 * j - 1 && n <= 4 * j + 3) ? (bf16)0x3f80u : (bf16)0u; }
}
constexpr int CM_A = 0, CM_B = 17408, CM_H = 17408 + 34816;
__device__ __forceinline__ void nsa_compress_phase(Frame& F, const bf16* P1, const float* pos, const bf16* W1t, const bf16* W2t, bf16* KCMP, bf16* VCMP) {
    LAS char* lds = (LAS char*)F.lds;
    const int tid = F.tid, wid = F.wave, lane = F.lane, fr = lane & 15, fq = lane >> 4;
    for (int item = F.bid; item < 128; item += F.G) {
        const int nt = item & 7, g = (item >> 3) & 3, b = (item >> 5) & 1, which = item >> 6;
        const bf16* w1 = W1t + (size_t)which * HD * 32 * HD; const bf16* w2 = W2t + (size_t)which * HD * HD;
        const float* posw = pos + (size_t)which * 32 * HD;
        f32x4 acc[4];
#pragma unroll
        for (int k = 0; k < 4; ++k) acc[k] = (f32x4){0.f, 0.f, 0.f, 0.f};
        for (int l = 0; l < 32; ++l) {
            { const int r = tid >> 3, ch = (tid & 7) * 16, n = nt * 64 + r; unsigned w[8];
              if (n < NCMP) { const bf16* src = P1 + ((size_t)b * SEQ + 16 * n + l) * NSA_INP + P1_KC + which * KVW + g * HD + ch;
                  const v4u x0 = *(const v4u*)src, x1 = *(const v4u*)(src + 8); const unsigned xs[8] = {x0.x, x0.y, x0.z, x0.w, x1.x, x1.y, x1.z, x1.w};
#pragma unroll
                  for (int q = 0; q < 8; ++q) w[q] = pk2(bflo(xs[q]) + posw[l * HD + ch + 2 * q], bfhi(xs[q]) + posw[l * HD + ch + 2 * q + 1]);
              } else {
#pragma unroll
                  for (int q = 0; q < 8; ++q) w[q] = 0u; }
              LAS v4u* dst = (LAS v4u*)(lds + CM_A + r * 272 + ch * 2); dst[0] = (v4u){w[0], w[1], w[2], w[3]}; dst[1] = (v4u){w[4], w[5], w[6], w[7]}; }
            { const int e = tid >> 2, ch = (tid & 3) * 32; const bf16* src = w1 + (size_t)e * 32 * HD + l * HD + ch;
              const v4u x0 = *(const v4u*)src, x1 = *(const v4u*)(src + 8), x2 = *(const v4u*)(src + 16), x3 = *(const v4u*)(src + 24);
              LAS v4u* dst = (LAS v4u*)(lds + CM_B + e * 272 + ch * 2); dst[0] = x0; dst[1] = x1; dst[2] = x2; dst[3] = x3; }
            LDS_WAIT(); __syncthreads();
#pragma unroll
            for (int k = 0; k < 4; ++k) { const int tau = wid + 8 * k, ni = tau >> 3, ei = tau & 7;
                acc[k] += mma_tile<128>(lds + CM_A + ni * 16 * 272, 272, lds + CM_B + ei * 16 * 272, 272, fr, fq); }
            LDS_WAIT(); __syncthreads();
        }
#pragma unroll
        for (int k = 0; k < 4; ++k) { const int tau = wid + 8 * k, ni = tau >> 3, ei = tau & 7;
#pragma unroll
            for (int i = 0; i < 4; ++i) *(LAS unsigned short*)(lds + CM_H + (16 * ni + 4 * fq + i) * 272 + (16 * ei + fr) * 2) = (unsigned short)f2bf(gelu1(acc[k][i])); }
        { const int f = tid >> 2, ch = (tid & 3) * 32; const bf16* src = w2 + (size_t)f * HD + ch;
          const v4u x0 = *(const v4u*)src, x1 = *(const v4u*)(src + 8), x2 = *(const v4u*)(src + 16), x3 = *(const v4u*)(src + 24);
          LAS v4u* dst = (LAS v4u*)(lds + CM_B + f * 272 + ch * 2); dst[0] = x0; dst[1] = x1; dst[2] = x2; dst[3] = x3; }
        LDS_WAIT(); __syncthreads();
        bf16* outp = which ? VCMP : KCMP;
#pragma unroll
        for (int k = 0; k < 4; ++k) { const int tau = wid + 8 * k, ni = tau >> 3, fi = tau & 7;
            const f32x4 a2 = mma_tile<128>(lds + CM_H + ni * 16 * 272, 272, lds + CM_B + fi * 16 * 272, 272, fr, fq);
#pragma unroll
            for (int i = 0; i < 4; ++i) { const int n = nt * 64 + 16 * ni + 4 * fq + i;
                outp[(((size_t)b * NCMPP + n) * NSA_G + g) * HD + 16 * fi + fr] = (n < NCMP) ? (bf16)f2bf(a2[i]) : (bf16)0u; } }
        LDS_WAIT(); __syncthreads();
    }
}
__device__ __forceinline__ unsigned pick4(const unsigned (&a)[4], int i) { return i == 0 ? a[0] : (i == 1 ? a[1] : (i == 2 ? a[2] : a[3])); }
template <int MODE>
__device__ __forceinline__ void nsa_attn_phase(Frame& F, const bf16* P1, const bf16* Qsrc, const bf16* Ksrc, const bf16* Vsrc, const unsigned* SEL, float* O32, float* IMP, bf16* Ob) {
    const int tid = F.tid, wid = F.wave, lane = F.lane, r32 = lane & 31, hi = lane >> 5;
    LAS char* lds = (LAS char*)F.lds;
    LAS float* wsc = (LAS float*)(lds + ATT_WS_OFF + wid * 256);
    const int sr = tid >> 4, sc = (tid & 15) * 8;
    const int vb0 = (int)(uintptr_t)(lds + ATT_V_OFF) + v_rd_base(lane);
    constexpr int NTB = SEQ / 32, NU = BATCH * NSA_G * NTB;
    for (int rd = 0; ; ++rd) {
        const int idx = (rd & 1) ? rd * F.G + (F.G - 1 - F.bid) : rd * F.G + F.bid;
        if (rd * F.G >= NU) break;
        if (idx >= NU) continue;
        const int tb = NTB - 1 - idx / (BATCH * NSA_G), bg = idx % (BATCH * NSA_G), g = bg % NSA_G, b = bg / NSA_G;
        const size_t rowb = (size_t)b * SEQ; const int t0 = tb * 32, t = t0 + r32, head = g * NSA_R + wid;
        const bf16* Kh; const bf16* Vh; long ldk, ldv; int jlo, jhi;
        if (MODE <= 1) { Kh = Ksrc + ((size_t)b * NCMPP * NSA_G + g) * HD; ldk = NSA_G * HD; jlo = 0; jhi = (t0 >> 4) >> 6;
            if (MODE == 0) { Vh = Vsrc + ((size_t)b * NCMPP * NSA_G + g) * HD; ldv = NSA_G * HD; } else { Vh = Vsrc; ldv = NSLC; } }
        else { Kh = Ksrc + rowb * KVW + g * HD; ldk = KVW; Vh = P1 + rowb * NSA_INP + (MODE == 2 ? P1_VS : P1_VW) + g * HD; ldv = NSA_INP;
            jhi = (t0 + 31) >> 6; jlo = (MODE == 2) ? 0 : ((t0 - (WINDOW - 1) > 0 ? t0 - (WINDOW - 1) : 0) >> 6); }
        bf16x8 qr[8]; load_q(qr, Qsrc + (rowb + t) * (MODE <= 1 ? NSA_INP : DM) + head * HD + hi * 8);
        unsigned selw[4] = {0u, 0u, 0u, 0u}, uni[4] = {~0u, ~0u, ~0u, ~0u};
        if (MODE == 2) { const v4u sv = *(const v4u*)(SEL + ((rowb + t) * NSA_G + g) * 4); selw[0] = sv.x; selw[1] = sv.y; selw[2] = sv.z; selw[3] = sv.w;
#pragma unroll
            for (int q = 0; q < 4; ++q) { unsigned x = selw[q];
#pragma unroll
                for (int o = 1; o < 32; o <<= 1) x |= __shfl_xor(x, o);
                uni[q] = __builtin_amdgcn_readfirstlane(x); } }
        float m_reg = -1e30f, l_reg = 0.f; f32x16 o[4] = {};
        const int cur = t >> 6;
        for (int j = jlo; j <= jhi; ++j) {
            if (MODE == 2) { if (!((pick4(uni, j >> 5) >> (j & 31)) & 1u)) continue; }
            const int k0 = j * KVBLK;
            KVStage st; kv_load(st, Kh, Vh, ldk, ldv, k0, sr, sc);
            VM_WAIT(); __syncthreads(); kv_write(st, lds, sr, sc); LDS_WAIT(); __syncthreads();
            f32x16 p0, p1; qkt(p0, p1, lds + ATT_K_OFF, qr, r32, hi);
            unsigned vm0 = 0u, vm1 = 0u; bool full;
            if (MODE <= 1) { full = (16 * (k0 + 63) + 31 <= t0);
                if (!full) {
#pragma unroll
                    for (int r = 0; r < 16; ++r) { vm0 |= (16 * (k0 + crow(r, hi)) + 31 <= t) ? (1u << r) : 0u; vm1 |= (16 * (k0 + 32 + crow(r, hi)) + 31 <= t) ? (1u << r) : 0u; } } }
            else if (MODE == 2) { full = false; const bool mine = (pick4(selw, j >> 5) >> (j & 31)) & 1u;
                if (mine) { if (j < cur) { vm0 = 0xffffu; vm1 = 0xffffu; } else {
#pragma unroll
                    for (int r = 0; r < 16; ++r) { vm0 |= (k0 + crow(r, hi) <= t) ? (1u << r) : 0u; vm1 |= (k0 + 32 + crow(r, hi) <= t) ? (1u << r) : 0u; } } } }
            else { full = (k0 > t0 + 31 - WINDOW) && (k0 + 63 <= t0);
                if (!full) {
#pragma unroll
                    for (int r = 0; r < 16; ++r) { const int ka = k0 + crow(r, hi), kb = ka + 32;
                        vm0 |= (ka <= t && ka > t - WINDOW) ? (1u << r) : 0u; vm1 |= (kb <= t && kb > t - WINDOW) ? (1u << r) : 0u; } } }
            float alpha;
            if (full) softmax_tile<false>(p0, p1, 0u, 0u, m_reg, l_reg, alpha); else softmax_tile<true>(p0, p1, vm0, vm1, m_reg, l_reg, alpha);
            rescale_o(o, alpha, wsc, r32, hi);
            bf16x8 pa0, pa1, pa2, pa3; pack_p(p0, p1, pa0, pa1, pa2, pa3);
            pv_d0(o, vb0, pa0, pa1, pa2, pa3);
        }
        { float fac = l_reg > 0.f ? __builtin_amdgcn_rcpf(l_reg) : 0.f;
          if (MODE != 1) { const int br = MODE == 0 ? 0 : (MODE == 2 ? 1 : 2); fac *= sigmoidf_(bf2f(P1[(rowb + t) * NSA_INP + P1_GL + head * 3 + br])); }
          if (hi == 0) wsc[32 + r32] = fac; LDS_WAIT(); }
        if (MODE == 1) {
            float fc[16];
#pragma unroll
            for (int r = 0; r < 16; ++r) fc[r] = wsc[32 + crow(r, hi)];
            LDS_WAIT(); __syncthreads();
#pragma unroll
            for (int r = 0; r < 16; ++r) { const int orow = crow(r, hi);
#pragma unroll
                for (int d0 = 0; d0 < 4; ++d0) *(LAS float*)(lds + ((wid * 32 + orow) * 128 + d0 * 32 + r32) * 4) = o[d0][r] * fc[r]; }
            LDS_WAIT(); __syncthreads();
            { const int tok = tid >> 4, j8 = (tid & 15) * 8; f32x4 s0 = {0.f, 0.f, 0.f, 0.f}, s1 = {0.f, 0.f, 0.f, 0.f};
#pragma unroll
              for (int w = 0; w < 8; ++w) { const LAS f32x4* pp = (const LAS f32x4*)(lds + ((w * 32 + tok) * 128 + j8) * 4); s0 += pp[0]; s1 += pp[1]; }
              f32x4* dst = (f32x4*)(IMP + ((rowb + t0 + tok) * NSA_G + g) * NSLC + j8); dst[0] = s0; dst[1] = s1; }
            LDS_WAIT(); __syncthreads();
        } else {
#pragma unroll
            for (int r = 0; r < 16; ++r) { const int orow = crow(r, hi); const float fc = wsc[32 + orow];
                const size_t off = (rowb + t0 + orow) * DM + head * HD + r32;
#pragma unroll
                for (int d0 = 0; d0 < 4; ++d0) {
                    if (MODE == 0) O32[off + d0 * 32] = o[d0][r] * fc;
                    else if (MODE == 2) O32[off + d0 * 32] += o[d0][r] * fc;
                    else Ob[off + d0 * 32] = (bf16)f2bf(O32[off + d0 * 32] + o[d0][r] * fc); } }
            LDS_WAIT();
        }
    }
}
__device__ __forceinline__ void nsa_topk_phase(Frame& F, const float* IMP, unsigned* SEL) {
    LAS float* sc = (LAS float*)(F.lds + F.wave * 1024);
    const int gw = F.bid * NWAVES + F.wave, NGW = F.G * NWAVES, lane = F.lane;
    for (int it = gw; it < MTOK * NSA_G; it += NGW) {
        const int m = it / NSA_G, t = m & (SEQ - 1), cur = t >> 6;
        const float* ip = IMP + (size_t)it * NSLC;
        const float a0 = ip[lane], a1 = ip[64 + lane];
        sc[lane] = a0; sc[64 + lane] = a1; LDS_WAIT();
        const int j0 = lane, j1 = lane + 64;
        const bool f0 = (j0 == 0) || (j0 == cur) || (j0 == cur - 1), f1 = (j1 == cur) || (j1 == cur - 1);
        const bool c0 = !f0 && j0 <= cur, c1 = !f1 && j1 <= cur;
        const int nforced = cur >= 2 ? 3 : cur + 1, slots = NTOP - nforced;
        int rk0 = 0, rk1 = 0;
        const int ncand_hi = cur < NSLC ? cur : NSLC - 1;
        for (int i = 1; i <= ncand_hi; ++i) {
            const bool fi = (i == cur) || (i == cur - 1); if (fi) continue;
            const float v = sc[i];
            rk0 += (v > a0 || (v == a0 && i < j0)) ? 1 : 0; rk1 += (v > a1 || (v == a1 && i < j1)) ? 1 : 0;
        }
        const bool s0 = (f0 && j0 <= cur) || (c0 && rk0 < slots), s1 = (f1 && j1 <= cur) || (c1 && rk1 < slots);
        const unsigned long long m0 = __ballot(s0), m1 = __ballot(s1);
        if (lane == 0) { v4u w = {(unsigned)m0, (unsigned)(m0 >> 32), (unsigned)m1, (unsigned)(m1 >> 32)}; *(v4u*)(SEL + (size_t)it * 4) = w; }
        LDS_WAIT();
    }
}

#ifndef STAGE
#define STAGE 3
#endif
#define ZERO_OB_PHASE PH_BEGIN { v4u z = {0u, 0u, 0u, 0u}; v4u* p = (v4u*)Ob; const long n = (long)MTOK * DM / 8; \
            for (long i = (long)F.bid * NTHR + F.tid; i < n; i += (long)F.G * NTHR) p[i] = z; } PH_END
#define MIXER0_PHASES \
    PH_BEGIN hgrn_phase_a(F, BIG, (const float*)(ws + WS_LB), (bf16*)(ws + WS_QT), (float*)(ws + WS_OINTRA), (float*)(ws + WS_DS), (float*)(ws + WS_DEC)); \
             sb_phase(F, BIG, Ob); PH_END \
    PH_BEGIN hgrn_phase_b(F, (const float*)(ws + WS_DS), (const float*)(ws + WS_DEC), (bf16*)(ws + WS_SPREV)); PH_END \
    PH_BEGIN hgrn_phase_c(F, BIG, (const bf16*)(ws + WS_QT), (const float*)(ws + WS_OINTRA), (const bf16*)(ws + WS_SPREV), args.in[IN_HGRN_NW], Ob); PH_END
#if STAGE <= 2
#define MIXER1_PHASES ZERO_OB_PHASE
#else
#define MIXER1_PHASES \
    PH_BEGIN nsa_rope_phase(F, BIG, (bf16*)(ws + WS_QROT), (bf16*)(ws + WS_KSROT), (bf16*)(ws + WS_KWROT), (bf16*)(ws + WS_OVL)); \
             nsa_compress_phase(F, BIG, args.in[IN_NSA_CMP_POS], (const bf16*)(ws + WS_W_C1), (const bf16*)(ws + WS_W_C2), (bf16*)(ws + WS_KCMP), (bf16*)(ws + WS_VCMP)); PH_END \
    PH_BEGIN nsa_attn_phase<0>(F, BIG, BIG, (const bf16*)(ws + WS_KCMP), (const bf16*)(ws + WS_VCMP), nullptr, (float*)(ws + WS_O32), nullptr, nullptr); \
             nsa_attn_phase<1>(F, BIG, BIG, (const bf16*)(ws + WS_KCMP), (const bf16*)(ws + WS_OVL), nullptr, nullptr, (float*)(ws + WS_IMP), nullptr); PH_END \
    PH_BEGIN nsa_topk_phase(F, (const float*)(ws + WS_IMP), (unsigned*)(ws + WS_SEL)); PH_END \
    PH_BEGIN nsa_attn_phase<2>(F, BIG, (const bf16*)(ws + WS_QROT), (const bf16*)(ws + WS_KSROT), nullptr, (const unsigned*)(ws + WS_SEL), (float*)(ws + WS_O32), nullptr, nullptr); PH_END \
    PH_BEGIN nsa_attn_phase<3>(F, BIG, (const bf16*)(ws + WS_QROT), (const bf16*)(ws + WS_KWROT), nullptr, nullptr, (float*)(ws + WS_O32), nullptr, Ob); PH_END
#endif
#define PH_BEGIN if (pc >= lo && pc < hi) { F.fresh();
#define PH_END   if (pc + 1 < hi) { XcdBarrier bb_ = bar; asm volatile("" : "+s"(bb_.bar), "+s"(bb_.x)); xcd_barrier(bb_); } } ++pc;
template <int l>
__device__ __forceinline__ void layer_body(Frame& F, const Args& args, const XcdBarrier& bar, int& pc, const int lo, const int hi) {
    unsigned char* ws = args.ws;
    bf16* HB = (bf16*)(ws + WS_HB); float* Y = (float*)(ws + WS_Y); float* H32 = args.out;
    bf16* BIG = (bf16*)(ws + WS_BIG); bf16* Gm = (bf16*)(ws + WS_G); bf16* Ob = (bf16*)(ws + WS_O);
    bf16* XQ = (bf16*)(ws + WS_XQ); bf16* XO = (bf16*)(ws + WS_XO);
        const float* res0 = l == 0 ? args.in[IN_X] : H32;
        PH_BEGIN {
            const int N = l == 0 ? AB_IN : NSA_INP;
            pg8::Gemm g{HB, l == 0 ? (const bf16*)(ws + WS_W_ABIN) : (const bf16*)(ws + WS_W_NSAIN), MTOK, N, DM};
            pg8::StaticOrder S; S.init(MTOK, N, F.G, F.bid);
            pg8::EpiBf16<0> E{BIG, N, nullptr, 0, 0, 1.f};
            pg8::gemm_phase<pg8::EpiBf16<0>, pg8::StaticOrder, PG8_ALIGN, PG8_SP2>(F.lds + RING_OFF, g, S, E);
        } PH_END
#if STAGE <= 1
        ZERO_OB_PHASE
#else
        if (l == 0) {
            MIXER0_PHASES
        } else {
            MIXER1_PHASES
        }
#endif
        PH_BEGIN {
            pg8::Gemm g{Ob, l == 0 ? (const bf16*)(ws + WS_W_ABOUT) : (const bf16*)(ws + WS_W_NSAOUT), MTOK, DM, DM};
            pg8::StaticOrder S; S.init(MTOK, DM, F.G, F.bid);
            pg8::EpiRes E{Y, res0, DM, DN_ALPHA};
            pg8::gemm_phase<pg8::EpiRes, pg8::StaticOrder, PG8_ALIGN, PG8_SP2>(F.lds + RING_OFF, g, S, E);
        } PH_END
        PH_BEGIN ln_phase(F, Y, args.in[IN_LN_G] + (size_t)(l * 3 + 0) * DM, args.in[IN_LN_B] + (size_t)(l * 3 + 0) * DM, H32, HB); PH_END
        PH_BEGIN {
            {   pg8::Gemm g{HB, (const bf16*)(ws + WS_W_XQ) + (size_t)l * XW * DM, MTOK, XW, DM};
                pg8::RangeOrder S; S.init(MTOK, XW, 0, 128, F.bid);
                pg8::EpiBf16<0> E{XQ, XW, nullptr, 0, 0, 1.f};
                pg8::gemm_phase<pg8::EpiBf16<0>, pg8::RangeOrder, PG8_ALIGN, PG8_SP2>(F.lds + RING_OFF, g, S, E); }
            {   pg8::Gemm g{(const bf16*)(ws + WS_MEMB), (const bf16*)(ws + WS_W_XKV) + (size_t)l * 2 * XW * DM, BATCH * NMEM, 2 * XW, DM};
                pg8::RangeOrder S; S.init(BATCH * NMEM, 2 * XW, 128, 8, F.bid);
                pg8::EpiBf16<0> E{(bf16*)(ws + WS_XKV) + (size_t)l * BATCH * NMEM * 2 * XW, 2 * XW, nullptr, 0, 0, 1.f};
                pg8::gemm_phase<pg8::EpiBf16<0>, pg8::RangeOrder, PG8_ALIGN, PG8_SP2>(F.lds + RING_OFF, g, S, E); }
        } PH_END
        PH_BEGIN xattn_phase(F, XQ, (const bf16*)(ws + WS_XKV) + (size_t)l * BATCH * NMEM * 2 * XW, XO); PH_END
        PH_BEGIN {
            pg8::Gemm g{XO, (const bf16*)(ws + WS_W_XO) + (size_t)l * DM * XW, MTOK, DM, XW};
            pg8::StaticOrder S; S.init(MTOK, DM, F.G, F.bid);
            pg8::EpiRes E{Y, H32, DM, DN_ALPHA};
            pg8::gemm_phase<pg8::EpiRes, pg8::StaticOrder, PG8_ALIGN, PG8_SP2>(F.lds + RING_OFF, g, S, E);
        } PH_END
        PH_BEGIN ln_phase(F, Y, args.in[IN_LN_G] + (size_t)(l * 3 + 1) * DM, args.in[IN_LN_B] + (size_t)(l * 3 + 1) * DM, H32, HB); PH_END
        PH_BEGIN {
            pg8::Gemm g{HB, (const bf16*)(ws + WS_W_UP) + (size_t)l * DFF2 * DM, MTOK, DFF2, DM};
            pg8::StaticOrder S; S.init(MTOK, DFF2, F.G, F.bid);
            pg8::EpiBf16<0> E{BIG, DFF2, nullptr, 0, 0, 1.f};
            pg8::gemm_phase<pg8::EpiBf16<0>, pg8::StaticOrder, PG8_ALIGN, PG8_SP2>(F.lds + RING_OFF, g, S, E);
        } PH_END
        PH_BEGIN convglu_phase(F, BIG, args.in[IN_FFN_CONV] + (size_t)l * 3 * DFF, Gm); PH_END
        PH_BEGIN {
            pg8::Gemm g{Gm, (const bf16*)(ws + WS_W_DOWN) + (size_t)l * DM * DFF, MTOK, DM, DFF};
            pg8::StaticOrder S; S.init(MTOK, DM, F.G, F.bid);
            pg8::EpiRes E{Y, H32, DM, DN_ALPHA};
            pg8::gemm_phase<pg8::EpiRes, pg8::StaticOrder, PG8_ALIGN, PG8_SP2>(F.lds + RING_OFF, g, S, E);
        } PH_END
        PH_BEGIN ln_phase(F, Y, args.in[IN_LN_G] + (size_t)(l * 3 + 2) * DM, args.in[IN_LN_B] + (size_t)(l * 3 + 2) * DM, H32, HB); PH_END
}
__global__ void __launch_bounds__(NTHR, 2) mega_fwd(Args args) {
    extern __shared__ __attribute__((aligned(16))) unsigned char lds_raw[];
    Frame F;
    F.lds = (LAS unsigned char*)lds_raw; F.ws = args.ws;
    F.tid = threadIdx.x; F.lane = F.tid & 63; F.wave = __builtin_amdgcn_readfirstlane(F.tid >> 6); F.G = gridDim.x;
    unsigned char* ws = args.ws;
    gu32* ctl = (gu32*)(ws + WS_CTL);
    for (int u = F.tid; u < (LDS_BYTES - LDSCTL_OFF) / 4; u += NTHR) ((LAS unsigned*)(F.lds + LDSCTL_OFF))[u] = 0u;
    __syncthreads();
    volatile LAS unsigned* MISC = (volatile LAS unsigned*)(F.lds + MISC_OFF);
    XcdBarrier bar = xcd_barrier_post((unsigned*)(ctl + CW_BAR), MISC + 8);
    const int lo = args.ph_lo, hi = args.ph_hi; int pc = 0;
    bf16* HB = (bf16*)(ws + WS_HB); float* Y = (float*)(ws + WS_Y); float* H32 = args.out;
    bf16* BIG = (bf16*)(ws + WS_BIG); bf16* Gm = (bf16*)(ws + WS_G); bf16* Ob = (bf16*)(ws + WS_O);
    bf16* XQ = (bf16*)(ws + WS_XQ); bf16* XO = (bf16*)(ws + WS_XO);

    PH_BEGIN p0_prologue(F, args); PH_END

    layer_body<0>(F, args, bar, pc, lo, hi);
    layer_body<1>(F, args, bar, pc, lo, hi);
}

extern "C" void kernel_launch(void* const* d_in, const int* in_sizes, int n_in, void* d_out, int out_size, void* d_ws, size_t ws_size, hipStream_t stream) {
    static int grid = 0;
    if (grid == 0) {
        if (n_in != 19 || in_sizes[0] != MTOK * DM || out_size != MTOK * DM || ws_size < WS_END) {
            fprintf(stderr, "kernel_launch: shape mismatch n_in %d in0 %d out %d ws %zu (need %zu)\n", n_in, n_in > 0 ? in_sizes[0] : -1, out_size, ws_size, (size_t)WS_END); grid = -1; return; }
        int dev = 0, cus = 0, per_cu = 0;
        if (hipGetDevice(&dev) != hipSuccess || hipDeviceGetAttribute(&cus, hipDeviceAttributeMultiprocessorCount, dev) != hipSuccess) { grid = -1; return; }
        if (hipFuncSetAttribute((const void*)mega_fwd, hipFuncAttributeMaxDynamicSharedMemorySize, LDS_BYTES) != hipSuccess) { fprintf(stderr, "kernel_launch: hipFuncSetAttribute failed\n"); grid = -1; return; }
        if (hipOccupancyMaxActiveBlocksPerMultiprocessor(&per_cu, (const void*)mega_fwd, NTHR, LDS_BYTES) != hipSuccess || per_cu < 1)
            fprintf(stderr, "kernel_launch: note: occupancy query reports %d workgroups per CU\n", per_cu);
        (void)hipGetLastError();
        grid = cus;
    }
    if (grid < 0) return;
    if (hipMemsetAsync((char*)d_ws + WS_CTL, 0, CTL_ZERO_BYTES, stream) != hipSuccess) { fprintf(stderr, "kernel_launch: memset failed\n"); return; }
    Args a{};
    for (int i = 0; i < 19; ++i) a.in[i] = (const float*)d_in[i];
    a.out = (float*)d_out; a.ws = (unsigned char*)d_ws; a.ph_lo = 0; a.ph_hi = 1 << 20;
    hipLaunchKernelGGL(mega_fwd, dim3(grid), dim3(NTHR), LDS_BYTES, stream, a);
    const hipError_t le = hipPeekAtLastError();
    if (le != hipSuccess) fprintf(stderr, "kernel_launch: launch failed: %s\n", hipGetErrorName(le));
}
```

Measured before the change: 16.34 ms.

## Double-buffer attention KV tiles via async global-to-LDS DMA and skip dead blocks

```diff
diff --git a/kernel.hip b/kernel.hip
--- a/kernel.hip
+++ b/kernel.hip
@@ -93,6 +93,10 @@
     }
     __device__ __forceinline__ void a_ready(const Unit&) const {}
     __device__ __forceinline__ void done(const Unit&) const {}
+};
+
+struct ZeroOrder : StaticOrder {
+    __host__ __device__ bool next(int i, Unit& u) const { const bool r = StaticOrder::next(i, u); u.pm = 0; u.pn = 0; return r; }
 };
 template <class Epi, class Sched, bool ALIGN_EPI = false, bool SP2 = false>
 __device__ __forceinline__ void gemm_phase(PG8_LAS unsigned char* lds, const Gemm g, const Sched& S, const Epi& E) {
@@ -379,7 +383,7 @@
 
 constexpr int ATT_D = 128, KVBLK = 64;
 constexpr int SHM_V = KVBLK * ATT_D * 2, SHM_K = KVBLK * ATT_D * 2;
-constexpr int ATT_K_OFF = 0, ATT_V_OFF = SHM_K, ATT_WS_OFF = SHM_K + SHM_V;
+constexpr int ATT_K_OFF = 0, ATT_V_OFF = SHM_K, ATT_BUF = SHM_K + SHM_V, ATT_WS_OFF = 2 * ATT_BUF;
 constexpr int ATT_X_OFF = ATT_WS_OFF + NWAVES * 256;
 #define KSWZ(row, colB) ((row) * 256 + ((colB) ^ (((row) & 7) << 4)))
 __device__ __forceinline__ int crow(int r, int hi) { return (r & 3) + 8 * (r >> 2) + 4 * hi; }
@@ -428,6 +432,20 @@
 __device__ __forceinline__ void kv_write(const KVStage& s, LAS char* lds, int sr, int sc) {
   *(LAS bf16x8*)(lds + ATT_V_OFF + v_st(sr, sc)) = s.vs0; *(LAS bf16x8*)(lds + ATT_V_OFF + v_st(32 + sr, sc)) = s.vs1;
   *(LAS bf16x8*)(lds + ATT_K_OFF + KSWZ(sr, sc * 2)) = s.ks0; *(LAS bf16x8*)(lds + ATT_K_OFF + KSWZ(32 + sr, sc * 2)) = s.ks1;
+}
+struct KVDma { int ko[2], vo[2]; };
+__device__ __forceinline__ void kv_dma_init(KVDma& d, int ldk, int ldv, int wid, int lane) {
+#pragma unroll
+  for (int i = 0; i < 2; ++i) { const int p = wid * 2 + i;
+    const int row = p * 4 + (lane >> 4), cp = lane & 15; d.ko[i] = row * ldk + ((cp ^ (row & 7)) << 3);
+    const int sub = p * 2 + (lane >> 5), kk = (sub >> 2) * 8 + ((lane & 31) >> 2), k = (kk & ~0xC) | ((kk & 4) << 1) | ((kk & 8) >> 1), c = (sub & 3) * 32 + (lane & 3) * 8;
+    d.vo[i] = k * ldv + c; }
+}
+__device__ __forceinline__ void kv_dma(const KVDma& d, const bf16* Kt, const bf16* Vt, LAS char* lds, int buf, int wid) {
+#pragma unroll
+  for (int i = 0; i < 2; ++i) {
+    __builtin_amdgcn_global_load_lds((const unsigned*)(Kt + d.ko[i]), (LAS unsigned*)(lds + buf + ATT_K_OFF + (wid * 2 + i) * 1024), 16, 0, 0);
+    __builtin_amdgcn_global_load_lds((const unsigned*)(Vt + d.vo[i]), (LAS unsigned*)(lds + buf + ATT_V_OFF + (wid * 2 + i) * 1024), 16, 0, 0); }
 }
 __device__ __forceinline__ void rescale_o(f32x16* o, float a, LAS float* al_l, int r32, int hi) {
   if (__any(a < 1.f)) { if (hi == 0) al_l[r32] = a; LDS_WAIT();
@@ -590,23 +608,25 @@
     const int tid = F.tid, wid = F.wave, lane = F.lane, r32 = lane & 31, hi = lane >> 5;
     LAS char* lds = (LAS char*)F.lds;
     LAS float* wsc = (LAS float*)(lds + ATT_WS_OFF + wid * 256);
-    const int sr = tid >> 4, sc = (tid & 15) * 8;
     const int vb0 = (int)(uintptr_t)(lds + ATT_V_OFF) + v_rd_base(lane);
+    KVDma dm; kv_dma_init(dm, 2 * XW, 2 * XW, wid, lane);
     constexpr int NU = (MTOK / 256) * XH;
     for (int u = F.bid; u < NU; u += F.G) {
         const int head = u % XH, rbk = u / XH, row0 = rbk * 256, b = row0 / SEQ;
         const bf16* Kh = XKV + (size_t)b * NMEM * 2 * XW + head * HD; const bf16* Vh = Kh + XW;
         bf16x8 qr[8]; load_q(qr, XQ + (size_t)(row0 + wid * 32 + r32) * XW + head * HD + hi * 8);
         float m_reg = -1e30f, l_reg = 0.f; f32x16 o[4] = {};
-        KVStage st; kv_load(st, Kh, Vh, 2 * XW, 2 * XW, 0, sr, sc);
+        __syncthreads();
+        kv_dma(dm, Kh, Vh, lds, 0, wid);
         for (int j = 0; j < NMEM / KVBLK; ++j) {
-            VM_WAIT(); __syncthreads(); kv_write(st, lds, sr, sc); LDS_WAIT(); __syncthreads();
-            if (j + 1 < NMEM / KVBLK) kv_load(st, Kh, Vh, 2 * XW, 2 * XW, (j + 1) * KVBLK, sr, sc);
-            f32x16 p0, p1; qkt(p0, p1, lds + ATT_K_OFF, qr, r32, hi);
+            const int buf = (j & 1) * ATT_BUF;
+            VM_WAIT(); __syncthreads();
+            if (j + 1 < NMEM / KVBLK) kv_dma(dm, Kh + (size_t)(j + 1) * KVBLK * 2 * XW, Vh + (size_t)(j + 1) * KVBLK * 2 * XW, lds, ATT_BUF - buf, wid);
+            f32x16 p0, p1; qkt(p0, p1, lds + buf + ATT_K_OFF, qr, r32, hi);
             float alpha; softmax_tile<false>(p0, p1, 0u, 0u, m_reg, l_reg, alpha);
             rescale_o(o, alpha, wsc, r32, hi);
             bf16x8 pa0, pa1, pa2, pa3; pack_p(p0, p1, pa0, pa1, pa2, pa3);
-            pv_d0(o, vb0, pa0, pa1, pa2, pa3);
+            pv_d0(o, vb0 + buf, pa0, pa1, pa2, pa3);
         }
         if (hi == 0) wsc[32 + r32] = l_reg; LDS_WAIT();
         bf16* Ow = XO + (size_t)(row0 + wid * 32) * XW + head * HD;
@@ -735,11 +755,12 @@
     }
 }
 
+constexpr float SB_CUT = -160.f;
 __device__ __forceinline__ void sb_phase(Frame& F, const bf16* P0, bf16* Ob) {
     const int tid = F.tid, wid = F.wave, lane = F.lane, r32 = lane & 31, hi = lane >> 5;
     LAS char* lds = (LAS char*)F.lds;
-    const int sr = tid >> 4, sc = (tid & 15) * 8;
     const int vb0 = (int)(uintptr_t)(lds + ATT_V_OFF) + v_rd_base(lane);
+    KVDma dm; kv_dma_init(dm, AB_IN, AB_IN, wid, lane);
     constexpr int NQB = SEQ / 256, NU = BATCH * B_HEADS * NQB;
     for (int rd = 0; ; ++rd) {
         const int idx = (rd & 1) ? rd * F.G + (F.G - 1 - F.bid) : rd * F.G + F.bid;
@@ -752,12 +773,21 @@
         bf16x8 qr[8]; load_q(qr, P0 + (rowb + t) * AB_IN + 4 * A_W + head * HD + hi * 8);
         float R = 0.f; f32x16 o[4] = {};
         const int jtop = (q0 + 254) >> 6;
-        KVStage st;
-        for (int j = jtop; j >= 0; --j) {
-            kv_load(st, Kh, Vh, AB_IN, AB_IN, j * KVBLK, sr, sc); VM_WAIT(); __syncthreads(); kv_write(st, lds, sr, sc); LDS_WAIT(); __syncthreads();
+        LAS unsigned* dflag = (LAS unsigned*)(lds + ATT_X_OFF);
+        if (lane == 0) { dflag[wid] = 0u; dflag[8 + wid] = 0u; }
+        LDS_WAIT(); __syncthreads();
+        kv_dma(dm, Kh + (size_t)jtop * KVBLK * AB_IN, Vh + (size_t)jtop * KVBLK * AB_IN, lds, 0, wid);
+        int buf = 0;
+        for (int j = jtop; j >= 0; --j, buf = ATT_BUF - buf) {
+            VM_WAIT(); __syncthreads();
+            { unsigned alld = 1u;
+#pragma unroll
+              for (int w = 0; w < NWAVES; ++w) alld &= dflag[((j + 1) & 1) * 8 + w];
+              if (__builtin_amdgcn_readfirstlane(alld)) break; }
+            if (j > 0) kv_dma(dm, Kh + (size_t)(j - 1) * KVBLK * AB_IN, Vh + (size_t)(j - 1) * KVBLK * AB_IN, lds, ATT_BUF - buf, wid);
             const int k0 = j * KVBLK;
             if (k0 < tw0 + 31) {
-                f32x16 p0, p1; qkt(p0, p1, lds + ATT_K_OFF, qr, r32, hi);
+                f32x16 p0, p1; qkt(p0, p1, lds + buf + ATT_K_OFF, qr, r32, hi);
                 const bool need_mask = (k0 + 63 >= tw0);
                 float L0[16], L1[16];
 #pragma unroll
@@ -793,12 +823,13 @@
                     p1[4 * gi + 1] = __builtin_amdgcn_exp2f(p1[4 * gi + 1] + r1); p1[4 * gi + 0] = __builtin_amdgcn_exp2f(p1[4 * gi + 0] + r0);
                 }
                 R = Rn;
+                { const unsigned dn = __all(R < SB_CUT) ? 1u : 0u; if (lane == 0) dflag[(j & 1) * 8 + wid] = dn; }
                 if (need_mask) {
 #pragma unroll
                     for (int r = 0; r < 16; ++r) { if (k0 + crow(r, hi) >= t) p0[r] = 0.f; if (k0 + 32 + crow(r, hi) >= t) p1[r] = 0.f; }
                 }
                 bf16x8 pa0, pa1, pa2, pa3; pack_p(p0, p1, pa0, pa1, pa2, pa3);
-                pv_d0(o, vb0, pa0, pa1, pa2, pa3);
+                pv_d0(o, vb0 + buf, pa0, pa1, pa2, pa3);
             }
         }
         bf16* Ow = Ob + (rowb + tw0) * DM + A_W + head * HD;
@@ -883,36 +914,47 @@
     const int tid = F.tid, wid = F.wave, lane = F.lane, r32 = lane & 31, hi = lane >> 5;
     LAS char* lds = (LAS char*)F.lds;
     LAS float* wsc = (LAS float*)(lds + ATT_WS_OFF + wid * 256);
-    const int sr = tid >> 4, sc = (tid & 15) * 8;
     const int vb0 = (int)(uintptr_t)(lds + ATT_V_OFF) + v_rd_base(lane);
+    KVDma dm; kv_dma_init(dm, MODE <= 1 ? NSA_G * HD : KVW, MODE == 0 ? NSA_G * HD : (MODE == 1 ? NSLC : NSA_INP), wid, lane);
     constexpr int NTB = SEQ / 32, NU = BATCH * NSA_G * NTB;
     for (int rd = 0; ; ++rd) {
         const int idx = (rd & 1) ? rd * F.G + (F.G - 1 - F.bid) : rd * F.G + F.bid;
         if (rd * F.G >= NU) break;
         if (idx >= NU) continue;
         const int tb = NTB - 1 - idx / (BATCH * NSA_G), bg = idx % (BATCH * NSA_G), g = bg % NSA_G, b = bg / NSA_G;
-        const size_t rowb = (size_t)b * SEQ; const int t0 = tb * 32, t = t0 + r32, head = g * NSA_R + wid;
+        const size_t rowb = (size_t)b * SEQ; const int t0 = tb * 32;
+        const int t = (MODE == 2) ? t0 + 4 * wid + (r32 >> 3) : t0 + r32, head = (MODE == 2) ? g * NSA_R + (r32 & 7) : g * NSA_R + wid;
         const bf16* Kh; const bf16* Vh; long ldk, ldv; int jlo, jhi;
         if (MODE <= 1) { Kh = Ksrc + ((size_t)b * NCMPP * NSA_G + g) * HD; ldk = NSA_G * HD; jlo = 0; jhi = (t0 >> 4) >> 6;
             if (MODE == 0) { Vh = Vsrc + ((size_t)b * NCMPP * NSA_G + g) * HD; ldv = NSA_G * HD; } else { Vh = Vsrc; ldv = NSLC; } }
         else { Kh = Ksrc + rowb * KVW + g * HD; ldk = KVW; Vh = P1 + rowb * NSA_INP + (MODE == 2 ? P1_VS : P1_VW) + g * HD; ldv = NSA_INP;
             jhi = (t0 + 31) >> 6; jlo = (MODE == 2) ? 0 : ((t0 - (WINDOW - 1) > 0 ? t0 - (WINDOW - 1) : 0) >> 6); }
         bf16x8 qr[8]; load_q(qr, Qsrc + (rowb + t) * (MODE <= 1 ? NSA_INP : DM) + head * HD + hi * 8);
-        unsigned selw[4] = {0u, 0u, 0u, 0u}, uni[4] = {~0u, ~0u, ~0u, ~0u};
+        unsigned selw[4] = {0u, 0u, 0u, 0u}, uni[4] = {~0u, ~0u, ~0u, ~0u}, wn[4] = {~0u, ~0u, ~0u, ~0u};
         if (MODE == 2) { const v4u sv = *(const v4u*)(SEL + ((rowb + t) * NSA_G + g) * 4); selw[0] = sv.x; selw[1] = sv.y; selw[2] = sv.z; selw[3] = sv.w;
-#pragma unroll
-            for (int q = 0; q < 4; ++q) { unsigned x = selw[q];
-#pragma unroll
-                for (int o = 1; o < 32; o <<= 1) x |= __shfl_xor(x, o);
+            LAS unsigned* un = (LAS unsigned*)(lds + ATT_X_OFF);
+#pragma unroll
+            for (int q = 0; q < 4; ++q) { unsigned x = selw[q]; x |= __shfl_xor(x, 8); x |= __shfl_xor(x, 16); wn[q] = __builtin_amdgcn_readfirstlane(x); if (lane == 0) un[wid * 4 + q] = wn[q]; }
+            LDS_WAIT(); __syncthreads();
+#pragma unroll
+            for (int q = 0; q < 4; ++q) { unsigned x = 0u;
+#pragma unroll
+                for (int w = 0; w < NWAVES; ++w) x |= un[w * 4 + q];
                 uni[q] = __builtin_amdgcn_readfirstlane(x); } }
         float m_reg = -1e30f, l_reg = 0.f; f32x16 o[4] = {};
         const int cur = t >> 6;
-        for (int j = jlo; j <= jhi; ++j) {
-            if (MODE == 2) { if (!((pick4(uni, j >> 5) >> (j & 31)) & 1u)) continue; }
+#define NSA_NEXT(jj) do { if (MODE == 2) { while ((jj) <= jhi && !((pick4(uni, (jj) >> 5) >> ((jj) & 31)) & 1u)) ++(jj); } } while (0)
+        int j = jlo; NSA_NEXT(j);
+        __syncthreads();
+        if (j <= jhi) kv_dma(dm, Kh + (size_t)j * KVBLK * ldk, Vh + (size_t)j * KVBLK * ldv, lds, 0, wid);
+        int buf = 0;
+        while (j <= jhi) {
+            int jn = j + 1; NSA_NEXT(jn);
             const int k0 = j * KVBLK;
-            KVStage st; kv_load(st, Kh, Vh, ldk, ldv, k0, sr, sc);
-            VM_WAIT(); __syncthreads(); kv_write(st, lds, sr, sc); LDS_WAIT(); __syncthreads();
-            f32x16 p0, p1; qkt(p0, p1, lds + ATT_K_OFF, qr, r32, hi);
+            VM_WAIT(); __syncthreads();
+            if (jn <= jhi) kv_dma(dm, Kh + (size_t)jn * KVBLK * ldk, Vh + (size_t)jn * KVBLK * ldv, lds, ATT_BUF - buf, wid);
+            if (MODE == 2 && !((pick4(wn, j >> 5) >> (j & 31)) & 1u)) { j = jn; buf = ATT_BUF - buf; continue; }
+            f32x16 p0, p1; qkt(p0, p1, lds + buf + ATT_K_OFF, qr, r32, hi);
             unsigned vm0 = 0u, vm1 = 0u; bool full;
             if (MODE <= 1) { full = (16 * (k0 + 63) + 31 <= t0);
                 if (!full) {
@@ -931,8 +973,10 @@
             if (full) softmax_tile<false>(p0, p1, 0u, 0u, m_reg, l_reg, alpha); else softmax_tile<true>(p0, p1, vm0, vm1, m_reg, l_reg, alpha);
             rescale_o(o, alpha, wsc, r32, hi);
             bf16x8 pa0, pa1, pa2, pa3; pack_p(p0, p1, pa0, pa1, pa2, pa3);
-            pv_d0(o, vb0, pa0, pa1, pa2, pa3);
-        }
+            pv_d0(o, vb0 + buf, pa0, pa1, pa2, pa3);
+            j = jn; buf = ATT_BUF - buf;
+        }
+#undef NSA_NEXT
         { float fac = l_reg > 0.f ? __builtin_amdgcn_rcpf(l_reg) : 0.f;
           if (MODE != 1) { const int br = MODE == 0 ? 0 : (MODE == 2 ? 1 : 2); fac *= sigmoidf_(bf2f(P1[(rowb + t) * NSA_INP + P1_GL + head * 3 + br])); }
           if (hi == 0) wsc[32 + r32] = fac; LDS_WAIT(); }
@@ -954,7 +998,7 @@
         } else {
 #pragma unroll
             for (int r = 0; r < 16; ++r) { const int orow = crow(r, hi); const float fc = wsc[32 + orow];
-                const size_t off = (rowb + t0 + orow) * DM + head * HD + r32;
+                const size_t off = (MODE == 2) ? (rowb + t0 + 4 * wid + (orow >> 3)) * DM + (g * NSA_R + (orow & 7)) * HD + r32 : (rowb + t0 + orow) * DM + head * HD + r32;
 #pragma unroll
                 for (int d0 = 0; d0 < 4; ++d0) {
                     if (MODE == 0) O32[off + d0 * 32] = o[d0][r] * fc;
@@ -996,22 +1040,26 @@
 #define ZERO_OB_PHASE PH_BEGIN { v4u z = {0u, 0u, 0u, 0u}; v4u* p = (v4u*)Ob; const long n = (long)MTOK * DM / 8; \
             for (long i = (long)F.bid * NTHR + F.tid; i < n; i += (long)F.G * NTHR) p[i] = z; } PH_END
 #define MIXER0_PHASES \
-    PH_BEGIN hgrn_phase_a(F, BIG, (const float*)(ws + WS_LB), (bf16*)(ws + WS_QT), (float*)(ws + WS_OINTRA), (float*)(ws + WS_DS), (float*)(ws + WS_DEC)); \
-             sb_phase(F, BIG, Ob); PH_END \
-    PH_BEGIN hgrn_phase_b(F, (const float*)(ws + WS_DS), (const float*)(ws + WS_DEC), (bf16*)(ws + WS_SPREV)); PH_END \
-    PH_BEGIN hgrn_phase_c(F, BIG, (const bf16*)(ws + WS_QT), (const float*)(ws + WS_OINTRA), (const bf16*)(ws + WS_SPREV), args.in[IN_HGRN_NW], Ob); PH_END
+    PH_BEGIN REP(10) hgrn_phase_a(F, BIG, (const float*)(ws + WS_LB), (bf16*)(ws + WS_QT), (float*)(ws + WS_OINTRA), (float*)(ws + WS_DS), (float*)(ws + WS_DEC)); \
+             REP(11) sb_phase(F, BIG, Ob); PH_END \
+    PH_BEGIN REP(12) hgrn_phase_b(F, (const float*)(ws + WS_DS), (const float*)(ws + WS_DEC), (bf16*)(ws + WS_SPREV)); PH_END \
+    PH_BEGIN REP(13) hgrn_phase_c(F, BIG, (const bf16*)(ws + WS_QT), (const float*)(ws + WS_OINTRA), (const bf16*)(ws + WS_SPREV), args.in[IN_HGRN_NW], Ob); PH_END
 #if STAGE <= 2
 #define MIXER1_PHASES ZERO_OB_PHASE
 #else
 #define MIXER1_PHASES \
-    PH_BEGIN nsa_rope_phase(F, BIG, (bf16*)(ws + WS_QROT), (bf16*)(ws + WS_KSROT), (bf16*)(ws + WS_KWROT), (bf16*)(ws + WS_OVL)); \
-             nsa_compress_phase(F, BIG, args.in[IN_NSA_CMP_POS], (const bf16*)(ws + WS_W_C1), (const bf16*)(ws + WS_W_C2), (bf16*)(ws + WS_KCMP), (bf16*)(ws + WS_VCMP)); PH_END \
-    PH_BEGIN nsa_attn_phase<0>(F, BIG, BIG, (const bf16*)(ws + WS_KCMP), (const bf16*)(ws + WS_VCMP), nullptr, (float*)(ws + WS_O32), nullptr, nullptr); \
-             nsa_attn_phase<1>(F, BIG, BIG, (const bf16*)(ws + WS_KCMP), (const bf16*)(ws + WS_OVL), nullptr, nullptr, (float*)(ws + WS_IMP), nullptr); PH_END \
-    PH_BEGIN nsa_topk_phase(F, (const float*)(ws + WS_IMP), (unsigned*)(ws + WS_SEL)); PH_END \
+    PH_BEGIN REP(14) { nsa_rope_phase(F, BIG, (bf16*)(ws + WS_QROT), (bf16*)(ws + WS_KSROT), (bf16*)(ws + WS_KWROT), (bf16*)(ws + WS_OVL)); \
+             nsa_compress_phase(F, BIG, args.in[IN_NSA_CMP_POS], (const bf16*)(ws + WS_W_C1), (const bf16*)(ws + WS_W_C2), (bf16*)(ws + WS_KCMP), (bf16*)(ws + WS_VCMP)); } PH_END \
+    PH_BEGIN REP(15) { nsa_attn_phase<0>(F, BIG, BIG, (const bf16*)(ws + WS_KCMP), (const bf16*)(ws + WS_VCMP), nullptr, (float*)(ws + WS_O32), nullptr, nullptr); \
+             nsa_attn_phase<1>(F, BIG, BIG, (const bf16*)(ws + WS_KCMP), (const bf16*)(ws + WS_OVL), nullptr, nullptr, (float*)(ws + WS_IMP), nullptr); } PH_END \
+    PH_BEGIN REP(16) nsa_topk_phase(F, (const float*)(ws + WS_IMP), (unsigned*)(ws + WS_SEL)); PH_END \
     PH_BEGIN nsa_attn_phase<2>(F, BIG, (const bf16*)(ws + WS_QROT), (const bf16*)(ws + WS_KSROT), nullptr, (const unsigned*)(ws + WS_SEL), (float*)(ws + WS_O32), nullptr, nullptr); PH_END \
-    PH_BEGIN nsa_attn_phase<3>(F, BIG, (const bf16*)(ws + WS_QROT), (const bf16*)(ws + WS_KWROT), nullptr, nullptr, (float*)(ws + WS_O32), nullptr, Ob); PH_END
+    PH_BEGIN REP(17) nsa_attn_phase<3>(F, BIG, (const bf16*)(ws + WS_QROT), (const bf16*)(ws + WS_KWROT), nullptr, nullptr, (float*)(ws + WS_O32), nullptr, Ob); PH_END
 #endif
+#ifndef REPMASK
+#define REPMASK 0u
+#endif
+#define REP(gid) for (int r_ = 0; r_ <= (int)((REPMASK >> (gid)) & 1u); ++r_)
 #define PH_BEGIN if (pc >= lo && pc < hi) { F.fresh();
 #define PH_END   if (pc + 1 < hi) { XcdBarrier bb_ = bar; asm volatile("" : "+s"(bb_.bar), "+s"(bb_.x)); xcd_barrier(bb_); } } ++pc;
 template <int l>
@@ -1021,7 +1069,7 @@
     bf16* BIG = (bf16*)(ws + WS_BIG); bf16* Gm = (bf16*)(ws + WS_G); bf16* Ob = (bf16*)(ws + WS_O);
     bf16* XQ = (bf16*)(ws + WS_XQ); bf16* XO = (bf16*)(ws + WS_XO);
         const float* res0 = l == 0 ? args.in[IN_X] : H32;
-        PH_BEGIN {
+        PH_BEGIN REP(1) {
             const int N = l == 0 ? AB_IN : NSA_INP;
             pg8::Gemm g{HB, l == 0 ? (const bf16*)(ws + WS_W_ABIN) : (const bf16*)(ws + WS_W_NSAIN), MTOK, N, DM};
             pg8::StaticOrder S; S.init(MTOK, N, F.G, F.bid);
@@ -1037,14 +1085,14 @@
             MIXER1_PHASES
         }
 #endif
-        PH_BEGIN {
+        PH_BEGIN REP(2) {
             pg8::Gemm g{Ob, l == 0 ? (const bf16*)(ws + WS_W_ABOUT) : (const bf16*)(ws + WS_W_NSAOUT), MTOK, DM, DM};
             pg8::StaticOrder S; S.init(MTOK, DM, F.G, F.bid);
             pg8::EpiRes E{Y, res0, DM, DN_ALPHA};
             pg8::gemm_phase<pg8::EpiRes, pg8::StaticOrder, PG8_ALIGN, PG8_SP2>(F.lds + RING_OFF, g, S, E);
         } PH_END
-        PH_BEGIN ln_phase(F, Y, args.in[IN_LN_G] + (size_t)(l * 3 + 0) * DM, args.in[IN_LN_B] + (size_t)(l * 3 + 0) * DM, H32, HB); PH_END
-        PH_BEGIN {
+        PH_BEGIN REP(7) ln_phase(F, Y, args.in[IN_LN_G] + (size_t)(l * 3 + 0) * DM, args.in[IN_LN_B] + (size_t)(l * 3 + 0) * DM, H32, HB); PH_END
+        PH_BEGIN REP(3) {
             {   pg8::Gemm g{HB, (const bf16*)(ws + WS_W_XQ) + (size_t)l * XW * DM, MTOK, XW, DM};
                 pg8::RangeOrder S; S.init(MTOK, XW, 0, 128, F.bid);
                 pg8::EpiBf16<0> E{XQ, XW, nullptr, 0, 0, 1.f};
@@ -1054,28 +1102,36 @@
                 pg8::EpiBf16<0> E{(bf16*)(ws + WS_XKV) + (size_t)l * BATCH * NMEM * 2 * XW, 2 * XW, nullptr, 0, 0, 1.f};
                 pg8::gemm_phase<pg8::EpiBf16<0>, pg8::RangeOrder, PG8_ALIGN, PG8_SP2>(F.lds + RING_OFF, g, S, E); }
         } PH_END
-        PH_BEGIN xattn_phase(F, XQ, (const bf16*)(ws + WS_XKV) + (size_t)l * BATCH * NMEM * 2 * XW, XO); PH_END
-        PH_BEGIN {
+        PH_BEGIN REP(9) xattn_phase(F, XQ, (const bf16*)(ws + WS_XKV) + (size_t)l * BATCH * NMEM * 2 * XW, XO); PH_END
+        PH_BEGIN REP(4) {
             pg8::Gemm g{XO, (const bf16*)(ws + WS_W_XO) + (size_t)l * DM * XW, MTOK, DM, XW};
             pg8::StaticOrder S; S.init(MTOK, DM, F.G, F.bid);
             pg8::EpiRes E{Y, H32, DM, DN_ALPHA};
             pg8::gemm_phase<pg8::EpiRes, pg8::StaticOrder, PG8_ALIGN, PG8_SP2>(F.lds + RING_OFF, g, S, E);
         } PH_END
-        PH_BEGIN ln_phase(F, Y, args.in[IN_LN_G] + (size_t)(l * 3 + 1) * DM, args.in[IN_LN_B] + (size_t)(l * 3 + 1) * DM, H32, HB); PH_END
-        PH_BEGIN {
+        PH_BEGIN REP(7) ln_phase(F, Y, args.in[IN_LN_G] + (size_t)(l * 3 + 1) * DM, args.in[IN_LN_B] + (size_t)(l * 3 + 1) * DM, H32, HB); PH_END
+        PH_BEGIN REP(5) {
             pg8::Gemm g{HB, (const bf16*)(ws + WS_W_UP) + (size_t)l * DFF2 * DM, MTOK, DFF2, DM};
             pg8::StaticOrder S; S.init(MTOK, DFF2, F.G, F.bid);
             pg8::EpiBf16<0> E{BIG, DFF2, nullptr, 0, 0, 1.f};
             pg8::gemm_phase<pg8::EpiBf16<0>, pg8::StaticOrder, PG8_ALIGN, PG8_SP2>(F.lds + RING_OFF, g, S, E);
         } PH_END
-        PH_BEGIN convglu_phase(F, BIG, args.in[IN_FFN_CONV] + (size_t)l * 3 * DFF, Gm); PH_END
+#if (REPMASK >> 20) & 1
         PH_BEGIN {
+            pg8::Gemm g{HB, (const bf16*)(ws + WS_W_UP) + (size_t)l * DFF2 * DM, MTOK, DFF2, DM};
+            pg8::ZeroOrder S; S.init(MTOK, DFF2, F.G, F.bid);
+            pg8::EpiBf16<0> E{Gm, DFF2, nullptr, 0, 0, 1.f};
+            pg8::gemm_phase<pg8::EpiBf16<0>, pg8::ZeroOrder, PG8_ALIGN, PG8_SP2>(F.lds + RING_OFF, g, S, E);
+        } PH_END
+#endif
+        PH_BEGIN REP(8) convglu_phase(F, BIG, args.in[IN_FFN_CONV] + (size_t)l * 3 * DFF, Gm); PH_END
+        PH_BEGIN REP(6) {
             pg8::Gemm g{Gm, (const bf16*)(ws + WS_W_DOWN) + (size_t)l * DM * DFF, MTOK, DM, DFF};
             pg8::StaticOrder S; S.init(MTOK, DM, F.G, F.bid);
             pg8::EpiRes E{Y, H32, DM, DN_ALPHA};
             pg8::gemm_phase<pg8::EpiRes, pg8::StaticOrder, PG8_ALIGN, PG8_SP2>(F.lds + RING_OFF, g, S, E);
         } PH_END
-        PH_BEGIN ln_phase(F, Y, args.in[IN_LN_G] + (size_t)(l * 3 + 2) * DM, args.in[IN_LN_B] + (size_t)(l * 3 + 2) * DM, H32, HB); PH_END
+        PH_BEGIN REP(7) ln_phase(F, Y, args.in[IN_LN_G] + (size_t)(l * 3 + 2) * DM, args.in[IN_LN_B] + (size_t)(l * 3 + 2) * DM, H32, HB); PH_END
 }
 __global__ void __launch_bounds__(NTHR, 2) mega_fwd(Args args) {
     extern __shared__ __attribute__((aligned(16))) unsigned char lds_raw[];
@@ -1093,7 +1149,7 @@
     bf16* BIG = (bf16*)(ws + WS_BIG); bf16* Gm = (bf16*)(ws + WS_G); bf16* Ob = (bf16*)(ws + WS_O);
     bf16* XQ = (bf16*)(ws + WS_XQ); bf16* XO = (bf16*)(ws + WS_XO);
 
-    PH_BEGIN p0_prologue(F, args); PH_END
+    PH_BEGIN REP(0) p0_prologue(F, args); PH_END
 
     layer_body<0>(F, args, bar, pc, lo, hi);
     layer_body<1>(F, args, bar, pc, lo, hi);
```

Result: faster. 15.11 ms (-7.5%).
